# Kernel optimization log

Measured on AMD Instinct MI355X. Metric: run time of the kernel, lower is better.

## Reference

```python
"""Two-layer interleaved hybrid decoder trunk (causal).

Layer i uses token mixer (i mod 2): layer 0 = chunked gated DeltaNet, layer 1 = chunked
causal gMLP spatial gating. Each layer is wrapped in a macaron pair of half-step SwiGLU FFNs, and
every sub-layer uses sandwich RMSNorm:
    x = x + 0.5 * post1(FFN1(pre1(x)))
    x = x +       post2(MIX (pre2(x)))
    x = x + 0.5 * post3(FFN2(pre3(x)))
Input  x: (BATCH, SEQ, D_MODEL) float32.  Output: (BATCH, SEQ, D_MODEL).
"""
import math
import jax, jax.numpy as jnp
from jax import lax

D_MODEL = 1024
BATCH = 4
SEQ = 8192
DEPTH = 2

N_MIXERS = 2
D_FF = 2816
RMS_EPS = 1e-6
LN_EPS = 1e-5
DN_HEAD_DIM = 128
DN_HEADS = D_MODEL // DN_HEAD_DIM
DN_WIDTH = DN_HEADS * DN_HEAD_DIM
DN_CONV = 4
DN_CHUNK = 64
SG_WIDTH = 2 * D_MODEL
SG_GROUPS = 8
SG_CHUNK = 128
N_A = (DEPTH + 1) // 2
N_B = DEPTH // 2


def rmsnorm(x, g, eps=RMS_EPS):
    xf = x.astype(jnp.float32)
    y = xf * lax.rsqrt(jnp.mean(xf * xf, axis=-1, keepdims=True) + eps)
    return (y * g.astype(jnp.float32)).astype(x.dtype)


def layernorm(x, g, b, eps=LN_EPS):
    xf = x.astype(jnp.float32)
    mu = jnp.mean(xf, axis=-1, keepdims=True)
    xc = xf - mu
    y = xc * lax.rsqrt(jnp.mean(xc * xc, axis=-1, keepdims=True) + eps)
    return (y * g.astype(jnp.float32) + b.astype(jnp.float32)).astype(x.dtype)


def l2norm(x, eps=1e-6):
    return x * lax.rsqrt(jnp.sum(x * x, axis=-1, keepdims=True) + eps)


def swiglu(h, w_gate, w_up, w_down):
    return (jax.nn.silu(h @ w_gate) * (h @ w_up)) @ w_down


def causal_short_conv(x, w):
    K = w.shape[0]
    S = x.shape[1]
    xp = jnp.pad(x, ((0, 0), (K - 1, 0), (0, 0)))
    return sum(xp[:, j:j + S, :] * w[j] for j in range(K))


def gated_delta_rule(q, k, v, g, beta):
    '''Chunked gated delta rule.
    S_t = exp(g_t) S_{t-1} (I - beta_t k_t k_t^T) + beta_t k_t v_t^T (state [d_k, d_v]),
    o_t = S_t^T q_t.  q,k: [B,H,S,Dk]; v: [B,H,S,Dv]; g, beta: [B,H,S]; all float32.'''
    B, H, S, Dk = q.shape
    Dv = v.shape[-1]
    C = DN_CHUNK
    N = S // C
    q = q * (Dk ** -0.5)
    q = q.reshape(B, H, N, C, Dk)
    k = k.reshape(B, H, N, C, Dk)
    v = v.reshape(B, H, N, C, Dv)
    g = g.reshape(B, H, N, C)
    beta = beta.reshape(B, H, N, C)
    gc = jnp.cumsum(g, axis=-1)
    causal = jnp.tril(jnp.ones((C, C), dtype=bool))
    strict = jnp.tril(jnp.ones((C, C), dtype=bool), -1)
    diff = gc[..., :, None] - gc[..., None, :]
    decay = jnp.where(causal, jnp.exp(jnp.where(causal, diff, 0.0)), 0.0)
    k_beta = k * beta[..., None]
    v_beta = v * beta[..., None]
    L = jnp.where(strict, jnp.einsum('bhnid,bhnjd->bhnij', k_beta, k) * decay, 0.0)
    A = L + jnp.eye(C, dtype=jnp.float32)
    rhs = jnp.concatenate([v_beta, k_beta * jnp.exp(gc)[..., None]], axis=-1)
    sol = lax.linalg.triangular_solve(A, rhs, left_side=True, lower=True, unit_diagonal=True)
    u = sol[..., :Dv]
    w = sol[..., Dv:]
    attn = jnp.where(causal, jnp.einsum('bhnid,bhnjd->bhnij', q, k) * decay, 0.0)
    q_dec = q * jnp.exp(gc)[..., None]
    k_dec = k * jnp.exp(gc[..., -1:] - gc)[..., None]
    g_last = jnp.exp(gc[..., -1])

    def step(state, xs):
        u_i, w_i, attn_i, qd_i, kd_i, gl_i = xs
        v_new = u_i - jnp.einsum('bhck,bhkv->bhcv', w_i, state)
        o = jnp.einsum('bhck,bhkv->bhcv', qd_i, state) + jnp.einsum('bhij,bhjv->bhiv', attn_i, v_new)
        state = state * gl_i[..., None, None] + jnp.einsum('bhck,bhcv->bhkv', kd_i, v_new)
        return state, o

    xs = tuple(jnp.moveaxis(t, 2, 0) for t in (u, w, attn, q_dec, k_dec, g_last))
    s0 = jnp.zeros((B, H, Dk, Dv), jnp.float32)
    _, o = lax.scan(step, s0, xs)
    return jnp.moveaxis(o, 0, 2).reshape(B, H, S, Dv)


def gated_deltanet(h, w_in, conv_w, a_log, dt_bias, norm_g, w_out):
    B, S, _ = h.shape
    H, Dh, W = DN_HEADS, DN_HEAD_DIM, DN_WIDTH
    f32 = jnp.float32
    proj = h @ w_in
    qkv = proj[..., :3 * W]
    z = proj[..., 3 * W:4 * W]
    b_raw = proj[..., 4 * W:4 * W + H]
    a_raw = proj[..., 4 * W + H:]
    qkv = jax.nn.silu(causal_short_conv(qkv, conv_w))
    q, k, v = jnp.split(qkv, 3, axis=-1)
    to_heads = lambda t: t.reshape(B, S, H, Dh).transpose(0, 2, 1, 3).astype(f32)
    q = l2norm(to_heads(q))
    k = l2norm(to_heads(k))
    v = to_heads(v)
    beta = jax.nn.sigmoid(b_raw.astype(f32)).transpose(0, 2, 1)
    g = (-jnp.exp(a_log.astype(f32)) *
         jax.nn.softplus(a_raw.astype(f32) + dt_bias.astype(f32))).transpose(0, 2, 1)
    o = gated_delta_rule(q, k, v, g, beta).transpose(0, 2, 1, 3)
    o = rmsnorm(o, norm_g) * jax.nn.silu(z.reshape(B, S, H, Dh).astype(f32))
    return o.reshape(B, S, W).astype(h.dtype) @ w_out


def spatial_gating(h, w_in, b_in, ln_g, ln_b, w_s, b_s, w_out):
    B, S, _ = h.shape
    E, G, C = SG_WIDTH, SG_GROUPS, SG_CHUNK
    N = S // C
    zz = jax.nn.gelu(h @ w_in + b_in, approximate=False)
    u = zz[..., :E]
    v = layernorm(zz[..., E:], ln_g, ln_b)
    mask = jnp.tril(jnp.ones((C, C), dtype=bool))
    w_c = jnp.where(mask, w_s, 0.0)
    vg = v.reshape(B, N, C, G, E // G)
    mixed = jnp.einsum('gts,bnsgc->bntgc', w_c, vg) + b_s.T[None, None, :, :, None]
    return (u * mixed.reshape(B, S, E)) @ w_out


def setup_inputs(seed: int = 0) -> dict:
    key = jax.random.key(seed)
    ks = jax.random.split(key, 20)
    D, F, H, Dh, W = D_MODEL, D_FF, DN_HEADS, DN_HEAD_DIM, DN_WIDTH
    E, G, C = SG_WIDTH, SG_GROUPS, SG_CHUNK
    nrm = jax.random.normal
    x = nrm(ks[0], (BATCH, SEQ, D), jnp.float32)
    norm_g = 1.0 + 0.02 * nrm(ks[1], (DEPTH, 6, D), jnp.float32)
    ffn_w_gate = nrm(ks[2], (DEPTH, 2, D, F), jnp.float32) * D ** -0.5
    ffn_w_up = nrm(ks[3], (DEPTH, 2, D, F), jnp.float32) * D ** -0.5
    ffn_w_down = nrm(ks[4], (DEPTH, 2, F, D), jnp.float32) * F ** -0.5
    dn_w_in = nrm(ks[5], (N_A, D, 4 * W + 2 * H), jnp.float32) * D ** -0.5
    dn_conv_w = nrm(ks[6], (N_A, DN_CONV, 3 * W), jnp.float32) * DN_CONV ** -0.5
    dn_a_log = jnp.log(jax.random.uniform(ks[7], (N_A, H), jnp.float32, minval=1.0, maxval=16.0))
    dt = jnp.exp(jax.random.uniform(ks[8], (N_A, H), jnp.float32,
                                    minval=math.log(1e-3), maxval=math.log(1e-1)))
    dn_dt_bias = dt + jnp.log(-jnp.expm1(-dt))
    dn_norm_g = 1.0 + 0.02 * nrm(ks[9], (N_A, Dh), jnp.float32)
    dn_w_out = nrm(ks[10], (N_A, W, D), jnp.float32) * W ** -0.5
    sg_w_in = nrm(ks[11], (N_B, D, 2 * E), jnp.float32) * D ** -0.5
    sg_b_in = 0.02 * nrm(ks[12], (N_B, 2 * E), jnp.float32)
    sg_ln_g = 1.0 + 0.02 * nrm(ks[13], (N_B, E), jnp.float32)
    sg_ln_b = 0.02 * nrm(ks[14], (N_B, E), jnp.float32)
    sg_w_s = nrm(ks[15], (N_B, G, C, C), jnp.float32) * C ** -0.5
    sg_b_s = 1.0 + 0.02 * nrm(ks[16], (N_B, G, C), jnp.float32)
    sg_w_out = nrm(ks[17], (N_B, E, D), jnp.float32) * E ** -0.5
    return {'x': x, 'norm_g': norm_g, 'ffn_w_gate': ffn_w_gate, 'ffn_w_up': ffn_w_up,
            'ffn_w_down': ffn_w_down, 'dn_w_in': dn_w_in, 'dn_conv_w': dn_conv_w,
            'dn_a_log': dn_a_log, 'dn_dt_bias': dn_dt_bias, 'dn_norm_g': dn_norm_g,
            'dn_w_out': dn_w_out, 'sg_w_in': sg_w_in, 'sg_b_in': sg_b_in, 'sg_ln_g': sg_ln_g,
            'sg_ln_b': sg_ln_b, 'sg_w_s': sg_w_s, 'sg_b_s': sg_b_s, 'sg_w_out': sg_w_out}


def reference(x, norm_g, ffn_w_gate, ffn_w_up, ffn_w_down, dn_w_in, dn_conv_w, dn_a_log,
              dn_dt_bias, dn_norm_g, dn_w_out, sg_w_in, sg_b_in, sg_ln_g, sg_ln_b, sg_w_s,
              sg_b_s, sg_w_out):
    for i in range(DEPTH):
        ng = norm_g[i]
        h = rmsnorm(x, ng[0])
        x = x + 0.5 * rmsnorm(swiglu(h, ffn_w_gate[i, 0], ffn_w_up[i, 0], ffn_w_down[i, 0]), ng[1])
        h = rmsnorm(x, ng[2])
        j = i // N_MIXERS
        if i % N_MIXERS == 0:
            m = gated_deltanet(h, dn_w_in[j], dn_conv_w[j], dn_a_log[j], dn_dt_bias[j],
                               dn_norm_g[j], dn_w_out[j])
        else:
            m = spatial_gating(h, sg_w_in[j], sg_b_in[j], sg_ln_g[j], sg_ln_b[j], sg_w_s[j],
                               sg_b_s[j], sg_w_out[j])
        x = x + rmsnorm(m, ng[3])
        h = rmsnorm(x, ng[4])
        x = x + 0.5 * rmsnorm(swiglu(h, ffn_w_gate[i, 1], ffn_w_up[i, 1], ffn_w_down[i, 1]), ng[5])
    return x
```

## Files before the change

### kernel.hip

```cpp
#include <hip/hip_runtime.h>
#include <hip/hip_cooperative_groups.h>
#include <cstdio>
namespace cg = cooperative_groups;

#ifndef MK_ONE_LAUNCH
#define MK_ONE_LAUNCH 1
#endif

#define LAS __attribute__((address_space(3)))
typedef unsigned short bf16_t;
typedef short bf16x8 __attribute__((ext_vector_type(8)));
typedef float f32x4 __attribute__((ext_vector_type(4)));
typedef float f32x2 __attribute__((ext_vector_type(2)));
typedef unsigned u32x4 __attribute__((ext_vector_type(4)));
typedef unsigned u32x2 __attribute__((ext_vector_type(2)));

constexpr int T = 32768, DM = 1024, FF = 2816, SEQ = 8192;
constexpr int NTHR = 512;
constexpr size_t MiB = 1048576;
constexpr size_t SZ_WGU = (size_t)5632 * 1024 * 2, SZ_WD = (size_t)1024 * 2816 * 2;
constexpr size_t OFF_WGU = 0;
constexpr size_t OFF_WD = OFF_WGU + 4 * SZ_WGU;
constexpr size_t OFF_WDNIN = OFF_WD + 4 * SZ_WD;
constexpr size_t OFF_WDNOUT = OFF_WDNIN + (size_t)4352 * 1024 * 2;
constexpr size_t OFF_WSGIN = OFF_WDNOUT + (size_t)1024 * 1024 * 2;
constexpr size_t OFF_WSGOUT = OFF_WSGIN + (size_t)4096 * 1024 * 2;
constexpr size_t OFF_WS = OFF_WSGOUT + (size_t)1024 * 2048 * 2;
constexpr size_t OFF_GL = OFF_WS + (size_t)8 * 128 * 128 * 2;
constexpr size_t OFF_STATS = OFF_GL + (size_t)4096 * 4;
constexpr size_t AR = 94 * MiB;
static_assert(OFF_STATS + (size_t)T * 8 <= AR, "weights region overflow");
constexpr size_t OFF_H = AR, OFF_Y = AR + 64 * MiB, OFF_ACT = AR + 192 * MiB;
constexpr size_t OFF_QKV = AR + 226 * MiB, OFF_P = AR, OFF_Z = AR + 64 * MiB, OFF_BA = AR + 128 * MiB, OFF_HALO = AR + 130 * MiB, OFF_N = AR + 139 * MiB;
constexpr size_t OFF_U = AR + 192 * MiB, OFF_V = AR + 64 * MiB;
constexpr size_t WS_END = AR + 418 * MiB;

struct Params {
    const float* x; const float* norm_g; const float* w_gate; const float* w_up; const float* w_down;
    const float* dn_w_in; const float* dn_conv_w; const float* dn_a_log; const float* dn_dt_bias; const float* dn_norm_g; const float* dn_w_out;
    const float* sg_w_in; const float* sg_b_in; const float* sg_ln_g; const float* sg_ln_b; const float* sg_w_s; const float* sg_b_s; const float* sg_w_out;
    float* out; unsigned char* ws;
};

typedef __bf16 bf16x2_t __attribute__((ext_vector_type(2)));
__device__ __forceinline__ unsigned cvt_pk_bf16(float lo, float hi) { f32x2 v = {lo, hi}; bf16x2_t r = __builtin_convertvector(v, bf16x2_t); return __builtin_bit_cast(unsigned, r); }
__device__ __forceinline__ float bf_lo(unsigned u) { return __uint_as_float(u << 16); }
__device__ __forceinline__ float bf_hi(unsigned u) { return __uint_as_float(u & 0xffff0000u); }
__device__ __forceinline__ float bf2f(bf16_t b) { return __uint_as_float(((unsigned)b) << 16); }
__device__ __forceinline__ float silu_f(float v) { return v / (1.0f + __expf(-v)); }
__device__ __forceinline__ float gelu_f(float v) {
    const float av = fabsf(v), t = __builtin_amdgcn_rcpf(av * 0.2316418882f + 1.0f);
    float q = t * 0.5307027145f + (-0.7265760135f); q = q * t + 0.7107068705f; q = q * t + (-0.142248368f); q = q * t + 0.127414796f; q = q * t;
    const float e = __builtin_amdgcn_exp2f((v * v) * (-0.72134752044f));
    const float m = v * (q * e);
    return v < 0.f ? m : v - m;
}
__host__ __device__ __forceinline__ int perm32(int rho) { const int n = rho >> 4, i = rho & 15; return 8 * (i >> 2) + 4 * n + (i & 3); }
__device__ __forceinline__ int otid() { int t = threadIdx.x; asm volatile("" : "+v"(t)); return t; }
__device__ __forceinline__ int obid() { int t = (int)blockIdx.x; asm volatile("" : "+s"(t)); return t; }
__device__ __forceinline__ int ogdim() { int t = (int)gridDim.x; asm volatile("" : "+s"(t)); return t; }
#define MF(x, y, acc) __builtin_amdgcn_mfma_f32_16x16x32_bf16((x), (y), (acc), 0, 0, 0)

namespace pg8 {
constexpr int BM = 256, BK = 64, HALF = 128, HTB = HALF * BK * 2, STAGE_BYTES = 8 * HTB, NXCD = 8, WGM = 8;
__host__ __device__ __forceinline__ int lds_byte(int r, int c) { const int st = (r >> 4) * 2 + (c >> 5), rr = r & 15, cc = c & 31, ob = rr * 64 + cc * 2; return st * 1024 + (ob ^ (((ob >> 9) & 1) << 5)); }
__host__ __device__ __forceinline__ void stage_rc(int b, int& R, int& C) { const int st = b / 1024, sb = b % 1024, swz = sb ^ (((sb >> 9) & 1) << 5); R = (st >> 1) * 16 + swz / 64; C = (st & 1) * 32 + (swz % 64) / 2; }
struct Unit { int pm, pn; };
struct Gemm { const bf16_t* A; const bf16_t* Bt; int M, N, K, lda; };
struct StaticOrder {
    int nM, nN, nwg, G, c;
    __host__ __device__ void init(int M, int N, int G_, int c_) { nM = M / BM; nN = N / BM; nwg = nM * nN; G = G_; c = c_; }
    __host__ __device__ bool next(int i, Unit& u) const {
        const long L = (long)i * G + c; if (L >= nwg) return false;
        int wgid = (int)L; { const int q = nwg / NXCD, r = nwg % NXCD, xcd = wgid % NXCD, off = wgid / NXCD; wgid = (xcd < r ? xcd * (q + 1) : r * (q + 1) + (xcd - r) * q) + off; }
        const int nig = WGM * nN, gid = wgid / nig, fm = gid * WGM, gsz = (nM - fm) < WGM ? (nM - fm) : WGM;
        u.pm = fm + ((wgid % nig) % gsz); u.pn = (wgid % nig) / gsz; return true;
    }
};

template <class Epi>
__device__ __forceinline__ void gemm_phase(LAS unsigned char* lds, const Gemm g, const StaticOrder& S, const Epi& E) {
    const int tid = otid(), wid = __builtin_amdgcn_readfirstlane(tid >> 6), lane = tid & 63, wr = wid >> 2, wc = wid & 3, fr = lane & 15, fq = lane >> 4;
    const int K = g.K, nt = K / BK, lda = g.lda;
    unsigned voffA[2], voffB[2];
#pragma unroll
    for (int i = 0; i < 2; ++i) { int R, C; stage_rc(tid * 16 + i * 8192, R, C);
        voffA[i] = (unsigned)(R * lda + C) * 2u; voffB[i] = (unsigned)(R * K + C) * 2u; }
    const size_t kstep = (size_t)(BK * 2);
    const size_t hstepA = (size_t)HALF * lda * 2, hstepB = (size_t)HALF * K * 2;
    const size_t tstepA = 2 * hstepA, tstepB = 2 * hstepB;
    const unsigned ldsw = (unsigned)wid * 1024u;
    const int aoff = lds_byte(wr * 64 + fr, fq * 8), boff = lds_byte(wc * 32 + fr, fq * 8);
#define PG8_SA(b, h) (((b) * 2 + (h)) * HTB)
#define PG8_SB(b, h) ((4 + (b) * 2 + (h)) * HTB)
#define PG8_STAGE(bufoff, gbase, voff) do { _Pragma("unroll") for (int _i = 0; _i < 2; ++_i) \
        __builtin_amdgcn_global_load_lds((const unsigned*)((const char*)(gbase) + (voff)[_i]), (LAS unsigned*)(lds + (bufoff) + ldsw + _i * 8192), 16, 0, 0); } while (0)
#define PG8_LDA(dst, b, h) do { _Pragma("unroll") for (int m = 0; m < 4; ++m) _Pragma("unroll") for (int k = 0; k < 2; ++k) dst[m][k] = *(const LAS bf16x8*)(lds + PG8_SA(b, h) + aoff + m * 2048 + k * 1024); } while (0)
#define PG8_LDB(dst, b, h) do { _Pragma("unroll") for (int n = 0; n < 2; ++n) _Pragma("unroll") for (int k = 0; k < 2; ++k) dst[n][k] = *(const LAS bf16x8*)(lds + PG8_SB(b, h) + boff + n * 2048 + k * 1024); } while (0)
#define PG8_MMA(ai, bj, At, Bt) do { __builtin_amdgcn_s_setprio(1); _Pragma("unroll") for (int m = 0; m < 4; ++m) _Pragma("unroll") for (int n = 0; n < 2; ++n) _Pragma("unroll") for (int k = 0; k < 2; ++k) \
        acc[ai][bj][m][n] = __builtin_amdgcn_mfma_f32_16x16x32_bf16(Bt[n][k], At[m][k], acc[ai][bj][m][n], 0, 0, 0); __builtin_amdgcn_s_setprio(0); } while (0)
#define PG8_WAIT_V(n) asm volatile("s_waitcnt vmcnt(" #n ")" ::: "memory")
#define PG8_WAIT_L(n) asm volatile("s_waitcnt lgkmcnt(" #n ")" ::: "memory")
#define PG8_BAR __builtin_amdgcn_s_barrier()
#define PG8_SCHED __builtin_amdgcn_sched_barrier(0)
    Unit cur, nxt; int ui = 0;
    if (!S.next(0, cur)) return;
    f32x4 acc[2][2][4][2];
#pragma unroll
    for (int a = 0; a < 2; ++a)
#pragma unroll
        for (int b = 0; b < 2; ++b)
#pragma unroll
            for (int m = 0; m < 4; ++m)
#pragma unroll
                for (int n = 0; n < 2; ++n) acc[a][b][m][n] = (f32x4){0.f, 0.f, 0.f, 0.f};
    bf16x8 At[4][2], B0[2][2], B1[2][2];
    const char* cA = (const char*)g.A + (size_t)cur.pm * tstepA; const char* cB = (const char*)g.Bt + (size_t)cur.pn * tstepB;
    PG8_STAGE(PG8_SB(0, 0), cB, voffB); PG8_STAGE(PG8_SA(0, 0), cA, voffA); PG8_STAGE(PG8_SB(0, 1), cB + hstepB, voffB); PG8_STAGE(PG8_SA(0, 1), cA + hstepA, voffA);
    if (wr == 1) PG8_BAR;
    PG8_WAIT_V(4); PG8_BAR;
    PG8_STAGE(PG8_SB(1, 0), cB + kstep, voffB); PG8_STAGE(PG8_SA(1, 0), cA + kstep, voffA); PG8_STAGE(PG8_SB(1, 1), cB + hstepB + kstep, voffB);
    PG8_WAIT_V(6); PG8_BAR;
    for (;;) {
        const bool has_next = S.next(ui + 1, nxt);
        const char* nA = has_next ? (const char*)g.A + (size_t)nxt.pm * tstepA : cA; const char* nB = has_next ? (const char*)g.Bt + (size_t)nxt.pn * tstepB : cB;
        for (int t = 0; t < nt; t += 2) {
            const bool last = (t == nt - 2);
            const char* a1 = cA + (size_t)(t + 1) * kstep;
            const char* a2 = last ? nA : cA + (size_t)(t + 2) * kstep; const char* b2 = last ? nB : cB + (size_t)(t + 2) * kstep;
            const char* a3 = a2 + kstep; const char* b3 = b2 + kstep;
            PG8_LDB(B0, 0, 0); PG8_SCHED; PG8_LDA(At, 0, 0); PG8_STAGE(PG8_SA(1, 1), a1 + hstepA, voffA);
            PG8_WAIT_L(8); PG8_BAR; PG8_WAIT_L(0); PG8_MMA(0, 0, At, B0); PG8_BAR; PG8_SCHED;
            PG8_LDB(B1, 0, 1); PG8_STAGE(PG8_SB(0, 0), b2, voffB);
            PG8_BAR; PG8_WAIT_L(0); PG8_MMA(0, 1, At, B1); PG8_BAR;
            PG8_LDA(At, 0, 1); PG8_STAGE(PG8_SA(0, 0), a2, voffA);
            PG8_BAR; PG8_WAIT_L(0); PG8_MMA(1, 0, At, B0); PG8_BAR; PG8_SCHED;
            PG8_STAGE(PG8_SB(0, 1), b2 + hstepB, voffB);
            PG8_WAIT_V(6); PG8_BAR; PG8_MMA(1, 1, At, B1); PG8_BAR;
            PG8_LDB(B0, 1, 0); PG8_SCHED; PG8_LDA(At, 1, 0); PG8_STAGE(PG8_SA(0, 1), a2 + hstepA, voffA);
            PG8_WAIT_L(8); PG8_BAR; PG8_WAIT_L(0); PG8_MMA(0, 0, At, B0); PG8_BAR; PG8_SCHED;
            PG8_LDB(B1, 1, 1); PG8_STAGE(PG8_SB(1, 0), b3, voffB);
            PG8_BAR; PG8_WAIT_L(0); PG8_MMA(0, 1, At, B1); PG8_BAR;
            PG8_LDA(At, 1, 1); PG8_STAGE(PG8_SA(1, 0), a3, voffA);
            PG8_BAR; PG8_WAIT_L(0); PG8_MMA(1, 0, At, B0); PG8_BAR; PG8_SCHED;
            PG8_STAGE(PG8_SB(1, 1), b3 + hstepB, voffB);
            PG8_WAIT_V(6); PG8_BAR; PG8_MMA(1, 1, At, B1); PG8_BAR;
        }
        E(acc, cur, wr, wc, fr, fq);
        if (!has_next) break;
#pragma unroll
        for (int a = 0; a < 2; ++a)
#pragma unroll
            for (int b = 0; b < 2; ++b)
#pragma unroll
                for (int m = 0; m < 4; ++m)
#pragma unroll
                    for (int n = 0; n < 2; ++n) acc[a][b][m][n] = (f32x4){0.f, 0.f, 0.f, 0.f};
        cur = nxt; cA = nA; cB = nB; ++ui;
    }
    PG8_WAIT_V(0);
    if (wr == 0) PG8_BAR;
    PG8_BAR;
#undef PG8_SA
#undef PG8_SB
#undef PG8_STAGE
#undef PG8_LDA
#undef PG8_LDB
#undef PG8_MMA
#undef PG8_WAIT_V
#undef PG8_WAIT_L
#undef PG8_BAR
#undef PG8_SCHED
}
}

struct EpiF32 {
    float* C; int ldc;
    __device__ __forceinline__ void operator()(const f32x4 (&acc)[2][2][4][2], const pg8::Unit& u, int wr, int wc, int fr, int fq) const {
        const int row0 = u.pm * 256 + wr * 64 + fr, col0 = u.pn * 256 + wc * 32 + 4 * fq;
#pragma unroll
        for (int ai = 0; ai < 2; ++ai)
#pragma unroll
            for (int m = 0; m < 4; ++m) { float* rowp = C + (size_t)(row0 + ai * 128 + m * 16) * ldc + col0;
#pragma unroll
                for (int bj = 0; bj < 2; ++bj)
#pragma unroll
                    for (int n = 0; n < 2; ++n) *(f32x4*)(rowp + bj * 128 + n * 16) = acc[ai][bj][m][n]; }
    }
};
struct EpiSwiGLU {
    bf16_t* O;
    __device__ __forceinline__ void operator()(const f32x4 (&acc)[2][2][4][2], const pg8::Unit& u, int wr, int wc, int fr, int fq) const {
        const int row0 = u.pm * 256 + wr * 64 + fr, col0 = u.pn * 128 + wc * 32 + 8 * fq;
#pragma unroll
        for (int ai = 0; ai < 2; ++ai)
#pragma unroll
            for (int m = 0; m < 4; ++m) {
                float v[8];
#pragma unroll
                for (int n = 0; n < 2; ++n)
#pragma unroll
                    for (int j = 0; j < 4; ++j) v[n * 4 + j] = silu_f(acc[ai][0][m][n][j]) * acc[ai][1][m][n][j];
                u32x4 w; w.x = cvt_pk_bf16(v[0], v[1]); w.y = cvt_pk_bf16(v[2], v[3]); w.z = cvt_pk_bf16(v[4], v[5]); w.w = cvt_pk_bf16(v[6], v[7]);
                *(u32x4*)(O + (size_t)(row0 + ai * 128 + m * 16) * FF + col0) = w;
            }
    }
};
struct EpiDnIn {
    bf16_t* QKV; bf16_t* Z; float* BA; bf16_t* HALO;
    __device__ __forceinline__ void operator()(const f32x4 (&acc)[2][2][4][2], const pg8::Unit& u, int wr, int wc, int fr, int fq) const {
        const int row0 = u.pm * 256 + wr * 64 + fr;
#pragma unroll
        for (int ai = 0; ai < 2; ++ai)
#pragma unroll
            for (int m = 0; m < 4; ++m) {
                const int r = row0 + ai * 128 + m * 16;
#pragma unroll
                for (int bj = 0; bj < 2; ++bj) {
                    const int c0 = u.pn * 256 + bj * 128 + wc * 32 + 8 * fq;
                    const f32x4 v0 = acc[ai][bj][m][0], v1 = acc[ai][bj][m][1];
                    if (u.pn < 16) {
                        u32x4 w; w.x = cvt_pk_bf16(v0[0], v0[1]); w.y = cvt_pk_bf16(v0[2], v0[3]); w.z = cvt_pk_bf16(v1[0], v1[1]); w.w = cvt_pk_bf16(v1[2], v1[3]);
                        if (u.pn < 12) {
                            *(u32x4*)(QKV + (size_t)r * 3072 + c0) = w;
                            const int rl = r & 63;
                            if (rl >= 61) *(u32x4*)(HALO + ((size_t)(r >> 6) * 3 + (rl - 61)) * 3072 + c0) = w;
                        } else *(u32x4*)(Z + (size_t)r * 1024 + (c0 - 3072)) = w;
                    } else if (c0 < 4112) { *(f32x4*)(BA + (size_t)r * 16 + (c0 - 4096)) = v0; *(f32x4*)(BA + (size_t)r * 16 + (c0 - 4096) + 4) = v1; }
                }
            }
    }
};
struct EpiSgIn {
    bf16_t* U; bf16_t* V; const float* bias;
    __device__ __forceinline__ void operator()(const f32x4 (&acc)[2][2][4][2], const pg8::Unit& u, int wr, int wc, int fr, int fq) const {
        const int row0 = u.pm * 256 + wr * 64 + fr;
        bf16_t* base = u.pn < 8 ? U : V;
        const int cb = (u.pn < 8 ? u.pn : u.pn - 8) * 256;
        f32x4 bv[2][2];
#pragma unroll
        for (int bj = 0; bj < 2; ++bj)
#pragma unroll
            for (int n = 0; n < 2; ++n) bv[bj][n] = *(const f32x4*)(bias + u.pn * 256 + bj * 128 + wc * 32 + 8 * fq + 4 * n);
#pragma unroll
        for (int ai = 0; ai < 2; ++ai)
#pragma unroll
            for (int m = 0; m < 4; ++m) {
                const int r = row0 + ai * 128 + m * 16;
#pragma unroll
                for (int bj = 0; bj < 2; ++bj) {
                    const int c0 = cb + bj * 128 + wc * 32 + 8 * fq;
                    const f32x4 v0 = acc[ai][bj][m][0] + bv[bj][0], v1 = acc[ai][bj][m][1] + bv[bj][1];
                    u32x4 w; w.x = cvt_pk_bf16(gelu_f(v0[0]), gelu_f(v0[1])); w.y = cvt_pk_bf16(gelu_f(v0[2]), gelu_f(v0[3]));
                    w.z = cvt_pk_bf16(gelu_f(v1[0]), gelu_f(v1[1])); w.w = cvt_pk_bf16(gelu_f(v1[2]), gelu_f(v1[3]));
                    *(u32x4*)(base + (size_t)r * 2048 + c0) = w;
                }
            }
    }
};

template <class Epi>
__device__ __forceinline__ void run_gemm(LAS unsigned char* lds, const bf16_t* A, int lda, const bf16_t* Bt, int M, int N, int K, const Epi& E) {
    pg8::Gemm g; g.A = A; g.Bt = Bt; g.M = M; g.N = N; g.K = K; g.lda = lda;
    pg8::StaticOrder S; S.init(M, N, (int)ogdim(), obid());
    pg8::gemm_phase<Epi>(lds, g, S, E);
}

__device__ __forceinline__ void prep_weights(const Params& p, LAS unsigned char* lds) {
    LAS float* tile = (LAS float*)lds;
    const int tid = otid();
    const int total = 4 * 1408 + 4 * 704 + 1088 + 256 + 1024 + 512;
    for (int unit = obid(); unit < total; unit += ogdim()) {
        int uu = unit, K, ldn, ncols; const float* src; bf16_t* dst; bool perm; int g, kt;
        if (uu < 5632) { const int i = uu / 1408; uu -= i * 1408; K = 1024; g = uu >> 3; kt = uu & 7;
            const int pn = g >> 3, bj = (g >> 2) & 1, wc = g & 3;
            src = (bj ? p.w_up : p.w_gate) + (size_t)i * 1024 * 2816 + (128 * pn + 32 * wc); ldn = 2816; ncols = 32; perm = true;
            dst = (bf16_t*)(p.ws + OFF_WGU + i * SZ_WGU);
        } else if ((uu -= 5632) < 2816) { const int i = uu / 704; uu -= i * 704; K = 2816; g = uu / 22; kt = uu % 22;
            src = p.w_down + (size_t)i * 2816 * 1024 + 32 * g; ldn = 1024; ncols = 32; perm = false; dst = (bf16_t*)(p.ws + OFF_WD + i * SZ_WD);
        } else if ((uu -= 2816) < 1088) { K = 1024; g = uu >> 3; kt = uu & 7; src = p.dn_w_in + 32 * g; ldn = 4112; ncols = 4112 - 32 * g; perm = true; dst = (bf16_t*)(p.ws + OFF_WDNIN);
        } else if ((uu -= 1088) < 256) { K = 1024; g = uu >> 3; kt = uu & 7; src = p.dn_w_out + 32 * g; ldn = 1024; ncols = 32; perm = false; dst = (bf16_t*)(p.ws + OFF_WDNOUT);
        } else if ((uu -= 256) < 1024) { K = 1024; g = uu >> 3; kt = uu & 7; src = p.sg_w_in + 32 * g; ldn = 4096; ncols = 32; perm = true; dst = (bf16_t*)(p.ws + OFF_WSGIN);
        } else { uu -= 1024; K = 2048; g = uu >> 4; kt = uu & 15; src = p.sg_w_out + 32 * g; ldn = 1024; ncols = 32; perm = false; dst = (bf16_t*)(p.ws + OFF_WSGOUT); }
        const int col = tid & 31, k0 = tid >> 5, kb = kt * 128;
#pragma unroll
        for (int kk = 0; kk < 8; ++kk) { const int k = k0 + 16 * kk; tile[k * 33 + col] = (col < ncols) ? src[(size_t)(kb + k) * ldn + col] : 0.f; }
        __syncthreads();
        const int rho = tid >> 4, kseg = tid & 15, sc = perm ? perm32(rho) : rho;
        float v[8];
#pragma unroll
        for (int i = 0; i < 8; ++i) v[i] = tile[(kseg * 8 + i) * 33 + sc];
        u32x4 w; w.x = cvt_pk_bf16(v[0], v[1]); w.y = cvt_pk_bf16(v[2], v[3]); w.z = cvt_pk_bf16(v[4], v[5]); w.w = cvt_pk_bf16(v[6], v[7]);
        *(u32x4*)(dst + (size_t)(g * 32 + rho) * K + kb + kseg * 8) = w;
        __syncthreads();
    }
    bf16_t* Ws = (bf16_t*)(p.ws + OFF_WS);
    for (int i = obid() * NTHR + tid; i < 8 * 128 * 128 / 2; i += ogdim() * NTHR) {
        const int e = i * 2, s = e & 127, t = (e >> 7) & 127;
        const f32x2 v = *(const f32x2*)(p.sg_w_s + e);
        ((unsigned*)Ws)[i] = cvt_pk_bf16(s <= t ? v.x : 0.f, (s + 1) <= t ? v.y : 0.f);
    }
}

__device__ __forceinline__ void phase_rowwise(const float* xin, float* xout, const float* y, const float* g_post, float coef, const float* g_pre, bf16_t* h) {
    const int tid_ = otid(), wid = tid_ >> 6, lane = tid_ & 63;
    for (int row = obid() * 8 + wid; row < T; row += ogdim() * 8) {
        f32x4 xv[4];
#pragma unroll
        for (int i = 0; i < 4; ++i) xv[i] = *(const f32x4*)(xin + (size_t)row * DM + i * 256 + lane * 4);
        if (y) {
            f32x4 yv[4]; float ss = 0.f;
#pragma unroll
            for (int i = 0; i < 4; ++i) { yv[i] = *(const f32x4*)(y + (size_t)row * DM + i * 256 + lane * 4); ss += yv[i][0] * yv[i][0] + yv[i][1] * yv[i][1] + yv[i][2] * yv[i][2] + yv[i][3] * yv[i][3]; }
#pragma unroll
            for (int o = 32; o >= 1; o >>= 1) ss += __shfl_xor(ss, o);
            const float rs = rsqrtf(ss * (1.0f / DM) + 1e-6f) * coef;
#pragma unroll
            for (int i = 0; i < 4; ++i) { const f32x4 gp = *(const f32x4*)(g_post + i * 256 + lane * 4); xv[i] += yv[i] * gp * rs; }
        }
#pragma unroll
        for (int i = 0; i < 4; ++i) *(f32x4*)(xout + (size_t)row * DM + i * 256 + lane * 4) = xv[i];
        if (g_pre) {
            float ss = 0.f;
#pragma unroll
            for (int i = 0; i < 4; ++i) ss += xv[i][0] * xv[i][0] + xv[i][1] * xv[i][1] + xv[i][2] * xv[i][2] + xv[i][3] * xv[i][3];
#pragma unroll
            for (int o = 32; o >= 1; o >>= 1) ss += __shfl_xor(ss, o);
            const float rs = rsqrtf(ss * (1.0f / DM) + 1e-6f);
#pragma unroll
            for (int i = 0; i < 4; ++i) { const f32x4 gp = *(const f32x4*)(g_pre + i * 256 + lane * 4); const f32x4 hv = xv[i] * gp * rs;
                u32x2 w; w.x = cvt_pk_bf16(hv[0], hv[1]); w.y = cvt_pk_bf16(hv[2], hv[3]);
                *(u32x2*)(h + (size_t)row * DM + i * 256 + lane * 4) = w; }
        }
    }
}

constexpr int QS_LD = 136, XT_LD = 72;
constexpr int L_LM = 0, L_SC = L_LM + 64 * 64 * 4, L_QS = L_SC + 5 * 64 * 4, L_KS = L_QS + 64 * QS_LD * 2, L_VS = L_KS + 64 * QS_LD * 2, L_AT = L_VS + 64 * QS_LD * 2,
              L_XT = L_AT + 64 * XT_LD * 2, L_KD = L_XT + 256 * XT_LD * 2, L_D1END = L_KD + 128 * XT_LD * 2;
static_assert(L_D1END <= 160 * 1024, "LDS");

__device__ __forceinline__ bf16x8 lds_frag(LAS unsigned char* base, int ld_elems, int r0, int k0, int fr, int fq) {
    return *(const LAS bf16x8*)(base + ((r0 + fr) * ld_elems + k0 + 8 * fq) * 2);
}

#define RELAUNDER() const int tid = otid(), wid = tid >> 6, lane = tid & 63, fr = lane & 15, fq = lane >> 4; (void)wid; (void)lane; (void)fr; (void)fq
__device__ __forceinline__ void phase_dn_local(const Params& p, int half, LAS unsigned char* lds) {
    bf16_t* QKV = (bf16_t*)(p.ws + OFF_QKV); const bf16_t* HALO = (const bf16_t*)(p.ws + OFF_HALO); const float* BA = (const float*)(p.ws + OFF_BA);
    bf16_t* Pg = (bf16_t*)(p.ws + OFF_P); bf16_t* Ng = (bf16_t*)(p.ws + OFF_N); float* GL = (float*)(p.ws + OFF_GL);
    LAS float* sc_gc = (LAS float*)(lds + L_SC); LAS float* sc_beta = sc_gc + 64; LAS float* sc_egc = sc_gc + 128; LAS float* sc_ekd = sc_gc + 192;
    LAS float* Lm = (LAS float*)(lds + L_LM);
    for (int item = obid(); item < 2048; item += ogdim()) {
        const int n = item & 127, h = (item >> 7) & 7, bl = item >> 10, b = half * 2 + bl;
        const int t0 = b * SEQ + n * 64;
        __syncthreads();
        {
            RELAUNDER();
            const int row = tid >> 3, seg = tid & 7;
#pragma unroll 1
            for (int part = 0; part < 3; ++part) {
                const int cb = part * 1024 + h * 128 + seg * 16;
                float a[16];
#pragma unroll
                for (int c = 0; c < 16; ++c) a[c] = 0.f;
#pragma unroll
                for (int j = 0; j < 4; ++j) {
                    const int rr = row - 3 + j;
                    const bf16_t* src = nullptr;
                    if (rr >= 0) src = QKV + (size_t)(t0 + rr) * 3072 + cb;
                    else if (n > 0) src = HALO + ((size_t)((t0 >> 6) - 1) * 3 + (rr + 3)) * 3072 + cb;
                    if (src) {
                        const u32x4 x0 = *(const u32x4*)src, x1 = *(const u32x4*)(src + 8);
                        const float* wj = p.dn_conv_w + j * 3072 + cb;
                        const f32x4 w0 = *(const f32x4*)wj, w1 = *(const f32x4*)(wj + 4), w2 = *(const f32x4*)(wj + 8), w3 = *(const f32x4*)(wj + 12);
                        a[0] += w0[0] * bf_lo(x0.x); a[1] += w0[1] * bf_hi(x0.x); a[2] += w0[2] * bf_lo(x0.y); a[3] += w0[3] * bf_hi(x0.y);
                        a[4] += w1[0] * bf_lo(x0.z); a[5] += w1[1] * bf_hi(x0.z); a[6] += w1[2] * bf_lo(x0.w); a[7] += w1[3] * bf_hi(x0.w);
                        a[8] += w2[0] * bf_lo(x1.x); a[9] += w2[1] * bf_hi(x1.x); a[10] += w2[2] * bf_lo(x1.y); a[11] += w2[3] * bf_hi(x1.y);
                        a[12] += w3[0] * bf_lo(x1.z); a[13] += w3[1] * bf_hi(x1.z); a[14] += w3[2] * bf_lo(x1.w); a[15] += w3[3] * bf_hi(x1.w);
                    }
                }
                float ss = 0.f;
#pragma unroll
                for (int c = 0; c < 16; ++c) { a[c] = silu_f(a[c]); ss += a[c] * a[c]; }
                float scl = 1.0f;
                if (part < 2) {
                    ss += __shfl_xor(ss, 1); ss += __shfl_xor(ss, 2); ss += __shfl_xor(ss, 4);
                    scl = rsqrtf(ss + 1e-6f) * (part == 0 ? 0.08838834764831845f : 1.0f);
                }
                u32x4 o0, o1;
                o0.x = cvt_pk_bf16(a[0] * scl, a[1] * scl); o0.y = cvt_pk_bf16(a[2] * scl, a[3] * scl); o0.z = cvt_pk_bf16(a[4] * scl, a[5] * scl); o0.w = cvt_pk_bf16(a[6] * scl, a[7] * scl);
                o1.x = cvt_pk_bf16(a[8] * scl, a[9] * scl); o1.y = cvt_pk_bf16(a[10] * scl, a[11] * scl); o1.z = cvt_pk_bf16(a[12] * scl, a[13] * scl); o1.w = cvt_pk_bf16(a[14] * scl, a[15] * scl);
                LAS unsigned char* dstp = lds + (part == 0 ? L_QS : part == 1 ? L_KS : L_VS) + (row * QS_LD + seg * 16) * 2;
                *(LAS u32x4*)dstp = o0; *(LAS u32x4*)(dstp + 16) = o1;
            }
        }
        if (otid() < 64) {
            const int lane = otid() & 63;
            const float braw = BA[(size_t)(t0 + lane) * 16 + h], araw = BA[(size_t)(t0 + lane) * 16 + 8 + h];
            const float beta = 1.0f / (1.0f + __expf(-braw));
            const float xx = araw + p.dn_dt_bias[h];
            const float sp = fmaxf(xx, 0.f) + log1pf(__expf(-fabsf(xx)));
            float g = -__expf(p.dn_a_log[h]) * sp;
#pragma unroll
            for (int o = 1; o < 64; o <<= 1) { const float t = __shfl_up(g, o); if (lane >= o) g += t; }
            const float glast = __shfl(g, 63);
            sc_gc[lane] = g; sc_beta[lane] = beta; sc_egc[lane] = __expf(g); sc_ekd[lane] = __expf(glast - g);
            if (lane == 0) GL[(b * 8 + h) * 128 + n] = __expf(glast);
        }
        __syncthreads();
        {
            RELAUNDER();
            const int kind = wid >> 2, fi = wid & 3;
            const int i = 16 * fi + fr; const float gci = sc_gc[i], bi = sc_beta[i];
            bf16x8 yf[4];
#pragma unroll
            for (int ks = 0; ks < 4; ++ks) yf[ks] = lds_frag(lds + (kind ? L_QS : L_KS), QS_LD, 16 * fi, 32 * ks, fr, fq);
            for (int fj = 0; fj < 4; ++fj) {
                f32x4 acc = (f32x4){0.f, 0.f, 0.f, 0.f};
                if (fj <= fi) {
#pragma unroll
                    for (int ks = 0; ks < 4; ++ks) acc = MF(lds_frag(lds + L_KS, QS_LD, 16 * fj, 32 * ks, fr, fq), yf[ks], acc);
                }
                const int j0 = 16 * fj + 4 * fq;
                float v[4];
#pragma unroll
                for (int r = 0; r < 4; ++r) { const int j = j0 + r; const bool keep = kind ? (j <= i) : (j < i);
                    v[r] = keep ? acc[r] * __expf(gci - sc_gc[j]) * (kind ? 1.0f : bi) : 0.f; }
                if (kind == 0) *(LAS f32x4*)(Lm + i * 64 + j0) = (f32x4){v[0], v[1], v[2], v[3]};
                else { u32x2 w; w.x = cvt_pk_bf16(v[0], v[1]); w.y = cvt_pk_bf16(v[2], v[3]); *(LAS u32x2*)(lds + L_AT + (i * XT_LD + j0) * 2) = w; }
            }
            const int dk = tid & 127, cq = tid >> 7;
            float kv[16];
#pragma unroll
            for (int c = 0; c < 16; ++c) kv[c] = bf2f(*(const LAS bf16_t*)(lds + L_KS + ((16 * cq + c) * QS_LD + dk) * 2)) * sc_ekd[16 * cq + c];
            u32x4 o0, o1;
            o0.x = cvt_pk_bf16(kv[0], kv[1]); o0.y = cvt_pk_bf16(kv[2], kv[3]); o0.z = cvt_pk_bf16(kv[4], kv[5]); o0.w = cvt_pk_bf16(kv[6], kv[7]);
            o1.x = cvt_pk_bf16(kv[8], kv[9]); o1.y = cvt_pk_bf16(kv[10], kv[11]); o1.z = cvt_pk_bf16(kv[12], kv[13]); o1.w = cvt_pk_bf16(kv[14], kv[15]);
            LAS unsigned char* dstp = lds + L_KD + (dk * XT_LD + 16 * cq) * 2;
            *(LAS u32x4*)dstp = o0; *(LAS u32x4*)(dstp + 16) = o1;
        }
        __syncthreads();
        if (otid() < 256) {
            RELAUNDER();
            float x[64];
            const bool isw = tid >= 128; const int cc = tid & 127;
            LAS unsigned char* srcm = lds + (isw ? L_KS : L_VS);
#pragma unroll
            for (int i = 0; i < 64; ++i) x[i] = bf2f(*(const LAS bf16_t*)(srcm + (i * QS_LD + cc) * 2)) * sc_beta[i] * (isw ? sc_egc[i] : 1.0f);
#pragma unroll
            for (int i = 1; i < 64; ++i) {
                float s = x[i];
#pragma unroll
                for (int j4 = 0; j4 < (i + 3) / 4; ++j4) {
                    const f32x4 l = *(const LAS f32x4*)(Lm + i * 64 + 4 * j4);
                    s -= l[0] * x[4 * j4]; s -= l[1] * x[4 * j4 + 1]; s -= l[2] * x[4 * j4 + 2]; s -= l[3] * x[4 * j4 + 3];
                }
                x[i] = s;
                __builtin_amdgcn_sched_barrier(0);
            }
            LAS unsigned char* dstp = lds + L_XT + tid * XT_LD * 2;
#pragma unroll
            for (int q = 0; q < 8; ++q) { u32x4 w; w.x = cvt_pk_bf16(x[8 * q], x[8 * q + 1]); w.y = cvt_pk_bf16(x[8 * q + 2], x[8 * q + 3]); w.z = cvt_pk_bf16(x[8 * q + 4], x[8 * q + 5]); w.w = cvt_pk_bf16(x[8 * q + 6], x[8 * q + 7]);
                *(LAS u32x4*)(dstp + q * 16) = w; }
        }
        __syncthreads();
        {
            RELAUNDER();
            LAS unsigned char* uT = lds + L_XT; LAS unsigned char* wT = lds + L_XT + 128 * XT_LD * 2;
            const int fi = wid & 3, cf0 = (wid >> 2) * 4, i = 16 * fi + fr;
            bf16x8 af[2];
#pragma unroll
            for (int ks = 0; ks < 2; ++ks) af[ks] = lds_frag(lds + L_AT, XT_LD, 16 * fi, 32 * ks, fr, fq);
            const float egi = sc_egc[i];
#pragma unroll
            for (int cf = 0; cf < 4; ++cf) {
                const int c0 = 16 * (cf0 + cf);
                f32x4 aw = (f32x4){0.f, 0.f, 0.f, 0.f}, au = aw;
#pragma unroll
                for (int ks = 0; ks < 2; ++ks) { aw = MF(lds_frag(wT, XT_LD, c0, 32 * ks, fr, fq), af[ks], aw); au = MF(lds_frag(uT, XT_LD, c0, 32 * ks, fr, fq), af[ks], au); }
                const u32x2 qv = *(const LAS u32x2*)(lds + L_QS + (i * QS_LD + c0 + 4 * fq) * 2);
                u32x2 wr_, wo;
                wr_.x = cvt_pk_bf16(bf_lo(qv.x) * egi - aw[0], bf_hi(qv.x) * egi - aw[1]); wr_.y = cvt_pk_bf16(bf_lo(qv.y) * egi - aw[2], bf_hi(qv.y) * egi - aw[3]);
                wo.x = cvt_pk_bf16(au[0], au[1]); wo.y = cvt_pk_bf16(au[2], au[3]);
                bf16_t* rowp = QKV + (size_t)(t0 + i) * 3072 + h * 128 + c0 + 4 * fq;
                *(u32x2*)rowp = wr_; *(u32x2*)(rowp + 1024) = wo;
            }
            bf16_t* Pn = Pg + (size_t)((bl * 8 + h) * 128 + n) * 16384; bf16_t* Nn = Ng + (size_t)((bl * 8 + h) * 128 + n) * 16384;
            bf16x8 kf[2], uf[2];
#pragma unroll
            for (int ks = 0; ks < 2; ++ks) { kf[ks] = lds_frag(lds + L_KD, XT_LD, 16 * wid, 32 * ks, fr, fq); uf[ks] = lds_frag(uT, XT_LD, 16 * wid, 32 * ks, fr, fq); }
#pragma unroll
            for (int cf = 0; cf < 8; ++cf) {
                f32x4 ap = (f32x4){0.f, 0.f, 0.f, 0.f}, an = ap;
#pragma unroll
                for (int ks = 0; ks < 2; ++ks) { ap = MF(lds_frag(wT, XT_LD, 16 * cf, 32 * ks, fr, fq), kf[ks], ap); an = MF(lds_frag(lds + L_KD, XT_LD, 16 * cf, 32 * ks, fr, fq), uf[ks], an); }
                u32x2 w1, w2; w1.x = cvt_pk_bf16(ap[0], ap[1]); w1.y = cvt_pk_bf16(ap[2], ap[3]); w2.x = cvt_pk_bf16(an[0], an[1]); w2.y = cvt_pk_bf16(an[2], an[3]);
                *(u32x2*)(Pn + (16 * wid + fr) * 128 + 16 * cf + 4 * fq) = w1;
                *(u32x2*)(Nn + (16 * wid + fr) * 128 + 16 * cf + 4 * fq) = w2;
            }
        }
    }
}

__device__ __forceinline__ void phase_dn_scan(const Params& p, int half, LAS unsigned char* lds) {
    const int tid = otid(), wid = tid >> 6, lane = tid & 63, fr = lane & 15, fq = lane >> 4;
    const bf16_t* Pg = (const bf16_t*)(p.ws + OFF_P); bf16_t* Ng = (bf16_t*)(p.ws + OFF_N); const float* GL = (const float*)(p.ws + OFF_GL);
    constexpr int ST_LD = 136;
    for (int item = obid(); item < 128; item += ogdim()) {
        const int slice = item & 7, bh = item >> 3, bl = bh >> 3, h = bh & 7, b = half * 2 + bl;
        const bf16_t* Pb = Pg + (size_t)((bl * 8 + h) * 128) * 16384 + (16 * wid + fr) * 128 + 8 * fq;
        bf16_t* Nb = Ng + (size_t)((bl * 8 + h) * 128) * 16384 + (slice * 16 + fr) * 128 + 16 * wid + 4 * fq;
        const float* glb = GL + (b * 8 + h) * 128;
        __syncthreads();
        float s[4] = {0.f, 0.f, 0.f, 0.f};
        *(LAS u32x2*)(lds + (fr * ST_LD + 16 * wid + 4 * fq) * 2) = (u32x2){0u, 0u};
        bf16x8 pf[4][4]; u32x2 nf[4]; float glf[4];
#define SC_LOAD(slot, nn) do { _Pragma("unroll") for (int ks = 0; ks < 4; ++ks) pf[slot][ks] = *(const bf16x8*)(Pb + (size_t)(nn) * 16384 + 32 * ks); \
        nf[slot] = *(const u32x2*)(Nb + (size_t)(nn) * 16384); glf[slot] = glb[nn]; } while (0)
        SC_LOAD(0, 0); SC_LOAD(1, 1); SC_LOAD(2, 2); SC_LOAD(3, 3);
        for (int n4 = 0; n4 < 128; n4 += 4) {
#pragma unroll
            for (int u = 0; u < 4; ++u) {
                const int n = n4 + u;
                __syncthreads();
                LAS unsigned char* stc = lds + (n & 1) * (16 * ST_LD * 2); LAS unsigned char* stn = lds + ((n + 1) & 1) * (16 * ST_LD * 2);
                f32x4 acc = (f32x4){0.f, 0.f, 0.f, 0.f};
#pragma unroll
                for (int ks = 0; ks < 4; ++ks) acc = MF(pf[u][ks], *(const LAS bf16x8*)(stc + (fr * ST_LD + 32 * ks + 8 * fq) * 2), acc);
                const float gl = glf[u];
                s[0] = gl * s[0] + bf_lo(nf[u].x) - acc[0]; s[1] = gl * s[1] + bf_hi(nf[u].x) - acc[1];
                s[2] = gl * s[2] + bf_lo(nf[u].y) - acc[2]; s[3] = gl * s[3] + bf_hi(nf[u].y) - acc[3];
                u32x2 w; w.x = cvt_pk_bf16(s[0], s[1]); w.y = cvt_pk_bf16(s[2], s[3]);
                *(LAS u32x2*)(stn + (fr * ST_LD + 16 * wid + 4 * fq) * 2) = w;
                *(u32x2*)(Nb + (size_t)n * 16384) = w;
                if (n + 4 < 128) SC_LOAD(u, n + 4);
            }
        }
#undef SC_LOAD
    }
}

__device__ __forceinline__ void phase_dn_out(const Params& p, int half) {
    const int tid = otid(), wid = tid >> 6, lane = tid & 63, fr = lane & 15, fq = lane >> 4;
#ifdef DBG_PSRC
    bf16_t* QKV = (bf16_t*)(p.ws + OFF_QKV); const bf16_t* Ng = (const bf16_t*)(p.ws + OFF_P); const bf16_t* Z = (const bf16_t*)(p.ws + OFF_Z);
#else
    bf16_t* QKV = (bf16_t*)(p.ws + OFF_QKV); const bf16_t* Ng = (const bf16_t*)(p.ws + OFF_N); const bf16_t* Z = (const bf16_t*)(p.ws + OFF_Z);
#endif
    for (int it = obid(); it < 1024; it += ogdim()) {
        const int item = it * 2 + (wid >> 2), fi = wid & 3;
        const int n = item & 127, h = (item >> 7) & 7, bl = item >> 10, b = half * 2 + bl;
        const int t = b * SEQ + n * 64 + 16 * fi + fr;
        f32x4 acc[8];
#pragma unroll
        for (int f = 0; f < 8; ++f) acc[f] = (f32x4){0.f, 0.f, 0.f, 0.f};
        if (n > 0) {
            const bf16_t* St = Ng + (size_t)((bl * 8 + h) * 128 + n - 1) * 16384 + fr * 128 + 8 * fq;
            const bf16_t* Rp = QKV + (size_t)t * 3072 + h * 128 + 8 * fq;
#pragma unroll
            for (int ks = 0; ks < 4; ++ks) {
                const bf16x8 rf = *(const bf16x8*)(Rp + 32 * ks);
#pragma unroll
                #ifdef DBG_RONLY
                for (int f = 0; f < 8; ++f) acc[f] = MF(rf, rf, acc[f]);
#else
                for (int f = 0; f < 8; ++f) acc[f] = MF(*(const bf16x8*)(St + f * 16 * 128 + 32 * ks), rf, acc[f]);
#endif
            }
        }
        bf16_t* op = QKV + (size_t)t * 3072 + 1024 + h * 128 + 4 * fq;
        float ss = 0.f;
#pragma unroll
        for (int f = 0; f < 8; ++f) { const u32x2 o1 = *(const u32x2*)(op + 16 * f);
            acc[f][0] += bf_lo(o1.x); acc[f][1] += bf_hi(o1.x); acc[f][2] += bf_lo(o1.y); acc[f][3] += bf_hi(o1.y);
            ss += acc[f][0] * acc[f][0] + acc[f][1] * acc[f][1] + acc[f][2] * acc[f][2] + acc[f][3] * acc[f][3]; }
        ss += __shfl_xor(ss, 16); ss += __shfl_xor(ss, 32);
        const float rs = rsqrtf(ss * (1.0f / 128.0f) + 1e-6f);
        const bf16_t* zp = Z + (size_t)t * 1024 + h * 128 + 4 * fq;
#pragma unroll
        for (int f = 0; f < 8; ++f) {
            const u32x2 zv = *(const u32x2*)(zp + 16 * f); const f32x4 gn = *(const f32x4*)(p.dn_norm_g + 16 * f + 4 * fq);
            u32x2 w; w.x = cvt_pk_bf16(acc[f][0] * rs * gn[0] * silu_f(bf_lo(zv.x)), acc[f][1] * rs * gn[1] * silu_f(bf_hi(zv.x)));
            w.y = cvt_pk_bf16(acc[f][2] * rs * gn[2] * silu_f(bf_lo(zv.y)), acc[f][3] * rs * gn[3] * silu_f(bf_hi(zv.y)));
            *(u32x2*)(op + 16 * f) = w;
        }
    }
}

__device__ __forceinline__ void phase_sg_stats(const Params& p) {
    const int tid_ = otid(), wid = tid_ >> 6, lane = tid_ & 63;
    const bf16_t* V = (const bf16_t*)(p.ws + OFF_V); float* ST = (float*)(p.ws + OFF_STATS);
    for (int row = obid() * 8 + wid; row < T; row += ogdim() * 8) {
        float v[32]; float sum = 0.f;
#pragma unroll
        for (int i = 0; i < 4; ++i) { const u32x4 x = *(const u32x4*)(V + (size_t)row * 2048 + i * 512 + lane * 8);
            v[8 * i] = bf_lo(x.x); v[8 * i + 1] = bf_hi(x.x); v[8 * i + 2] = bf_lo(x.y); v[8 * i + 3] = bf_hi(x.y); v[8 * i + 4] = bf_lo(x.z); v[8 * i + 5] = bf_hi(x.z); v[8 * i + 6] = bf_lo(x.w); v[8 * i + 7] = bf_hi(x.w); }
#pragma unroll
        for (int i = 0; i < 32; ++i) sum += v[i];
#pragma unroll
        for (int o = 32; o >= 1; o >>= 1) sum += __shfl_xor(sum, o);
        const float mean = sum * (1.0f / 2048.0f); float q = 0.f;
#pragma unroll
        for (int i = 0; i < 32; ++i) { const float d = v[i] - mean; q += d * d; }
#pragma unroll
        for (int o = 32; o >= 1; o >>= 1) q += __shfl_xor(q, o);
        if (lane == 0) *(f32x2*)(ST + (size_t)row * 2) = (f32x2){mean, rsqrtf(q * (1.0f / 2048.0f) + 1e-5f)};
    }
}

constexpr int VT_LD = 136;
__device__ __forceinline__ void phase_sg_mix(const Params& p, LAS unsigned char* lds) {
    const int tid = otid(), wid = tid >> 6, lane = tid & 63, fr = lane & 15, fq = lane >> 4;
    const bf16_t* V = (const bf16_t*)(p.ws + OFF_V); bf16_t* U = (bf16_t*)(p.ws + OFF_U); const float* ST = (const float*)(p.ws + OFF_STATS);
    const bf16_t* Ws = (const bf16_t*)(p.ws + OFF_WS);
    LAS float* lst = (LAS float*)(lds + 256 * VT_LD * 2);
    for (int item = obid(); item < 2048; item += ogdim()) {
        const int g = item & 7, cn = item >> 3, t0 = cn * 128;
        __syncthreads();
        if (tid < 256) lst[tid] = ST[(size_t)t0 * 2 + tid];
        __syncthreads();
        {
            const int c = tid & 255, sh = tid >> 8;
            const float lg = p.sg_ln_g[g * 256 + c], lb = p.sg_ln_b[g * 256 + c];
#pragma unroll 2
            for (int sg = 0; sg < 8; ++sg) {
                const int s0 = 64 * sh + 8 * sg; float v[8];
#pragma unroll
                for (int i = 0; i < 8; ++i) v[i] = (bf2f(V[(size_t)(t0 + s0 + i) * 2048 + g * 256 + c]) - lst[2 * (s0 + i)]) * lst[2 * (s0 + i) + 1] * lg + lb;
                u32x4 w; w.x = cvt_pk_bf16(v[0], v[1]); w.y = cvt_pk_bf16(v[2], v[3]); w.z = cvt_pk_bf16(v[4], v[5]); w.w = cvt_pk_bf16(v[6], v[7]);
                *(LAS u32x4*)(lds + (c * VT_LD + s0) * 2) = w;
            }
        }
        __syncthreads();
        f32x4 acc[8][2];
#pragma unroll
        for (int tf = 0; tf < 8; ++tf) { acc[tf][0] = (f32x4){0.f, 0.f, 0.f, 0.f}; acc[tf][1] = acc[tf][0]; }
        const bf16_t* Wg = Ws + (size_t)g * 16384 + fr * 128 + 8 * fq;
#pragma unroll
        for (int ks = 0; ks < 4; ++ks) {
            const bf16x8 v0 = lds_frag(lds, VT_LD, 32 * wid, 32 * ks, fr, fq), v1 = lds_frag(lds, VT_LD, 32 * wid + 16, 32 * ks, fr, fq);
#pragma unroll
            for (int tf = 0; tf < 8; ++tf) {
                if (32 * ks <= 16 * tf + 15) {
                    const bf16x8 wf = *(const bf16x8*)(Wg + tf * 16 * 128 + 32 * ks);
                    acc[tf][0] = MF(v0, wf, acc[tf][0]); acc[tf][1] = MF(v1, wf, acc[tf][1]);
                }
            }
        }
#pragma unroll
        for (int tf = 0; tf < 8; ++tf) {
            const int t = 16 * tf + fr; const float bs = p.sg_b_s[g * 128 + t];
#pragma unroll
            for (int cf = 0; cf < 2; ++cf) {
                bf16_t* up = U + (size_t)(t0 + t) * 2048 + g * 256 + 32 * wid + 16 * cf + 4 * fq;
                const u32x2 uv = *(const u32x2*)up;
                u32x2 w; w.x = cvt_pk_bf16(bf_lo(uv.x) * (acc[tf][cf][0] + bs), bf_hi(uv.x) * (acc[tf][cf][1] + bs));
                w.y = cvt_pk_bf16(bf_lo(uv.y) * (acc[tf][cf][2] + bs), bf_hi(uv.y) * (acc[tf][cf][3] + bs));
                *(u32x2*)up = w;
            }
        }
    }
}

constexpr int NPH = 27;
__device__ __forceinline__ void run_phase(const Params& p, int ph, LAS unsigned char* lds) {
    unsigned char* ws = p.ws;
    bf16_t* H = (bf16_t*)(ws + OFF_H); float* Y = (float*)(ws + OFF_Y); bf16_t* ACT = (bf16_t*)(ws + OFF_ACT);
    const float* ng = p.norm_g;
    int ffn = -1, sub = 0;
    if (ph >= 1 && ph <= 3) { ffn = 0; sub = ph - 1; }
    else if (ph >= 13 && ph <= 15) { ffn = 1; sub = ph - 13; }
    else if (ph >= 16 && ph <= 18) { ffn = 2; sub = ph - 16; }
    else if (ph >= 24 && ph <= 26) { ffn = 3; sub = ph - 24; }
    if (ffn >= 0) {
        if (sub == 0) { EpiSwiGLU e; e.O = ACT; run_gemm(lds, H, DM, (const bf16_t*)(ws + OFF_WGU + ffn * SZ_WGU), T, 2 * FF, DM, e); }
        else if (sub == 1) { EpiF32 e; e.C = Y; e.ldc = DM; run_gemm(lds, ACT, FF, (const bf16_t*)(ws + OFF_WD + ffn * SZ_WD), T, DM, FF, e); }
        else {
            const int layer = ffn >> 1, second = ffn & 1;
            const float* gpost = ng + (layer * 6 + (second ? 5 : 1)) * DM;
            const float* gpre = second ? (layer == 0 ? ng + (1 * 6 + 0) * DM : nullptr) : ng + (layer * 6 + 2) * DM;
            phase_rowwise(p.out, p.out, Y, gpost, 0.5f, gpre, H);
        }
        return;
    }
    switch (ph) {
    case 0: prep_weights(p, lds); phase_rowwise(p.x, p.out, nullptr, nullptr, 0.f, ng, H); break;
    case 4: { EpiDnIn e; e.QKV = (bf16_t*)(ws + OFF_QKV); e.Z = (bf16_t*)(ws + OFF_Z); e.BA = (float*)(ws + OFF_BA); e.HALO = (bf16_t*)(ws + OFF_HALO);
        run_gemm(lds, H, DM, (const bf16_t*)(ws + OFF_WDNIN), T, 4352, DM, e); } break;
    case 5: case 8: phase_dn_local(p, ph == 8 ? 1 : 0, lds); break;
    case 6: case 9: phase_dn_scan(p, ph == 9 ? 1 : 0, lds); break;
    case 7: case 10: phase_dn_out(p, ph == 10 ? 1 : 0); break;
    case 11: { EpiF32 e; e.C = Y; e.ldc = DM; run_gemm(lds, (const bf16_t*)(ws + OFF_QKV) + 1024, 3072, (const bf16_t*)(ws + OFF_WDNOUT), T, DM, DM, e); } break;
    case 12: phase_rowwise(p.out, p.out, Y, ng + 3 * DM, 1.0f, ng + 4 * DM, H); break;
    case 19: { EpiSgIn e; e.U = (bf16_t*)(ws + OFF_U); e.V = (bf16_t*)(ws + OFF_V); e.bias = p.sg_b_in;
        run_gemm(lds, H, DM, (const bf16_t*)(ws + OFF_WSGIN), T, 4096, DM, e); } break;
    case 20: phase_sg_stats(p); break;
    case 21: phase_sg_mix(p, lds); break;
    case 22: { EpiF32 e; e.C = Y; e.ldc = DM; run_gemm(lds, (const bf16_t*)(ws + OFF_U), 2048, (const bf16_t*)(ws + OFF_WSGOUT), T, DM, 2048, e); } break;
    case 23: phase_rowwise(p.out, p.out, Y, ng + (6 + 3) * DM, 1.0f, ng + (6 + 4) * DM, H); break;
    default: break;
    }
}

constexpr int LDS_BYTES = 140 * 1024;
static_assert(L_D1END <= LDS_BYTES && pg8::STAGE_BYTES <= LDS_BYTES && 256 * VT_LD * 2 + 1024 <= LDS_BYTES, "LDS budget");

__global__ __launch_bounds__(512, 2) void mega(Params p, int ph_lo, int ph_hi) {
    extern __shared__ __attribute__((aligned(16))) unsigned char shm[];
    LAS unsigned char* lds = (LAS unsigned char*)shm;
#ifdef TEST_PH
    run_phase(p, TEST_PH, lds);
#else
    for (int ph = ph_lo; ph < ph_hi; ++ph) {
        if (ph > ph_lo) cg::this_grid().sync();
        Params q = p;
        asm volatile("" : "+s"(q.ws), "+s"(q.out), "+s"(q.norm_g), "+s"(q.x));
        asm volatile("" : "+s"(q.dn_conv_w), "+s"(q.dn_a_log), "+s"(q.dn_dt_bias), "+s"(q.dn_norm_g));
        asm volatile("" : "+s"(q.sg_b_in), "+s"(q.sg_ln_g), "+s"(q.sg_ln_b), "+s"(q.sg_b_s));
        run_phase(q, ph, lds);
    }
#endif
}

extern "C" void kernel_launch(void* const* d_in, const int* in_sizes, int n_in, void* d_out, int out_size, void* d_ws, size_t ws_size, hipStream_t stream) {
    static int grid = 0;
    if (grid == 0) {
        if (n_in != 18 || in_sizes[0] != T * DM || out_size != T * DM || ws_size < WS_END) { fprintf(stderr, "kernel_launch: unexpected shapes (n_in %d, ws %zu, need %zu)\n", n_in, ws_size, (size_t)WS_END); grid = -1; return; }
        if (hipFuncSetAttribute((const void*)mega, hipFuncAttributeMaxDynamicSharedMemorySize, LDS_BYTES) != hipSuccess) { fprintf(stderr, "kernel_launch: hipFuncSetAttribute failed\n"); grid = -1; return; }
        int dev = 0, cus = 0, per_cu = 0;
        hipGetDevice(&dev); hipDeviceGetAttribute(&cus, hipDeviceAttributeMultiprocessorCount, dev);
        hipOccupancyMaxActiveBlocksPerMultiprocessor(&per_cu, (const void*)mega, NTHR, LDS_BYTES);
        if (per_cu < 1) { fprintf(stderr, "kernel_launch: occupancy query says 0 blocks per CU\n"); grid = -1; return; }
        grid = cus;
    }
    if (grid < 0) return;
    Params p{};
    p.x = (const float*)d_in[0]; p.norm_g = (const float*)d_in[1]; p.w_gate = (const float*)d_in[2]; p.w_up = (const float*)d_in[3]; p.w_down = (const float*)d_in[4];
    p.dn_w_in = (const float*)d_in[5]; p.dn_conv_w = (const float*)d_in[6]; p.dn_a_log = (const float*)d_in[7]; p.dn_dt_bias = (const float*)d_in[8]; p.dn_norm_g = (const float*)d_in[9];
    p.dn_w_out = (const float*)d_in[10]; p.sg_w_in = (const float*)d_in[11]; p.sg_b_in = (const float*)d_in[12]; p.sg_ln_g = (const float*)d_in[13]; p.sg_ln_b = (const float*)d_in[14];
    p.sg_w_s = (const float*)d_in[15]; p.sg_b_s = (const float*)d_in[16]; p.sg_w_out = (const float*)d_in[17];
    p.out = (float*)d_out; p.ws = (unsigned char*)d_ws;
#if MK_ONE_LAUNCH
    int lo = 0, hi = NPH;
    void* args[] = {&p, &lo, &hi};
    hipError_t e = hipLaunchCooperativeKernel((const void*)mega, dim3(grid), dim3(NTHR), args, LDS_BYTES, stream);
    if (e != hipSuccess) fprintf(stderr, "cooperative launch failed: %s (grid %d)\n", hipGetErrorString(e), grid);
#else
    for (int ph = 0; ph < NPH; ++ph) {
#ifdef SKIP_DN
        if (ph >= 4 && ph <= 12) continue;
#endif
#ifdef DBG_NOSCAN
        if (ph == 6 || ph == 9) continue;
        if (ph >= 8 && ph <= 10) continue;
#endif
#ifdef SKIP_SG
        if (ph >= 19 && ph <= 23) continue;
#endif
        hipLaunchKernelGGL(mega, dim3(grid), dim3(NTHR), LDS_BYTES, stream, p, ph, ph + 1);
    }
#endif
}
```

Measured before the change: 5.586 ms.

## Store GEMM outputs as bf16, vectorize weight prep, two-row rowwise, split scan accumulators

The projection GEMMs (FFN down, DeltaNet out, SG out) now write their results into Y as bf16 instead of fp32, which halves the write and read traffic of that intermediate, and the rowwise residual/norm phase reads bf16 and handles two rows per wave. Weight conversion now moves 64-column tiles with float4 loads, silu uses a hardware reciprocal, and the DeltaNet scan splits its MFMA chain into two accumulators and uses a raw barrier. A compile-time PROBE_REP dry-run timing harness is also added, off by default. The bf16 intermediate loses precision before the post-norm.

```diff
diff --git a/kernel.hip b/kernel.hip
--- a/kernel.hip
+++ b/kernel.hip
@@ -47,7 +47,7 @@
 __device__ __forceinline__ float bf_lo(unsigned u) { return __uint_as_float(u << 16); }
 __device__ __forceinline__ float bf_hi(unsigned u) { return __uint_as_float(u & 0xffff0000u); }
 __device__ __forceinline__ float bf2f(bf16_t b) { return __uint_as_float(((unsigned)b) << 16); }
-__device__ __forceinline__ float silu_f(float v) { return v / (1.0f + __expf(-v)); }
+__device__ __forceinline__ float silu_f(float v) { return v * __builtin_amdgcn_rcpf(1.0f + __expf(-v)); }
 __device__ __forceinline__ float gelu_f(float v) {
     const float av = fabsf(v), t = __builtin_amdgcn_rcpf(av * 0.2316418882f + 1.0f);
     float q = t * 0.5307027145f + (-0.7265760135f); q = q * t + 0.7107068705f; q = q * t + (-0.142248368f); q = q * t + 0.127414796f; q = q * t;
@@ -188,6 +188,20 @@
                     for (int n = 0; n < 2; ++n) *(f32x4*)(rowp + bj * 128 + n * 16) = acc[ai][bj][m][n]; }
     }
 };
+struct EpiBf16Y {
+    bf16_t* O;
+    __device__ __forceinline__ void operator()(const f32x4 (&acc)[2][2][4][2], const pg8::Unit& u, int wr, int wc, int fr, int fq) const {
+        const int row0 = u.pm * 256 + wr * 64 + fr, col0 = u.pn * 256 + wc * 32 + 8 * fq;
+#pragma unroll
+        for (int ai = 0; ai < 2; ++ai)
+#pragma unroll
+            for (int m = 0; m < 4; ++m) { bf16_t* rowp = O + (size_t)(row0 + ai * 128 + m * 16) * DM + col0;
+#pragma unroll
+                for (int bj = 0; bj < 2; ++bj) { const f32x4 v0 = acc[ai][bj][m][0], v1 = acc[ai][bj][m][1];
+                    u32x4 w; w.x = cvt_pk_bf16(v0[0], v0[1]); w.y = cvt_pk_bf16(v0[2], v0[3]); w.z = cvt_pk_bf16(v1[0], v1[1]); w.w = cvt_pk_bf16(v1[2], v1[3]);
+                    *(u32x4*)(rowp + bj * 128) = w; } }
+    }
+};
 struct EpiSwiGLU {
     bf16_t* O;
     __device__ __forceinline__ void operator()(const f32x4 (&acc)[2][2][4][2], const pg8::Unit& u, int wr, int wc, int fr, int fq) const {
@@ -269,29 +283,35 @@
 __device__ __forceinline__ void prep_weights(const Params& p, LAS unsigned char* lds) {
     LAS float* tile = (LAS float*)lds;
     const int tid = otid();
-    const int total = 4 * 1408 + 4 * 704 + 1088 + 256 + 1024 + 512;
+    const int total = 4 * 704 + 4 * 352 + 544 + 128 + 512 + 256;
     for (int unit = obid(); unit < total; unit += ogdim()) {
-        int uu = unit, K, ldn, ncols; const float* src; bf16_t* dst; bool perm; int g, kt;
-        if (uu < 5632) { const int i = uu / 1408; uu -= i * 1408; K = 1024; g = uu >> 3; kt = uu & 7;
-            const int pn = g >> 3, bj = (g >> 2) & 1, wc = g & 3;
-            src = (bj ? p.w_up : p.w_gate) + (size_t)i * 1024 * 2816 + (128 * pn + 32 * wc); ldn = 2816; ncols = 32; perm = true;
+        int uu = unit, K, ldn, ncols; const float* src; bf16_t* dst; bool perm; int g2, kt;
+        if (uu < 2816) { const int i = uu / 704; uu -= i * 704; K = 1024; g2 = uu >> 3; kt = uu & 7;
+            const int g = 2 * g2, pn = g >> 3, bj = (g >> 2) & 1, wc = g & 3;
+            src = (bj ? p.w_up : p.w_gate) + (size_t)i * 1024 * 2816 + (128 * pn + 32 * wc); ldn = 2816; ncols = 64; perm = true;
             dst = (bf16_t*)(p.ws + OFF_WGU + i * SZ_WGU);
-        } else if ((uu -= 5632) < 2816) { const int i = uu / 704; uu -= i * 704; K = 2816; g = uu / 22; kt = uu % 22;
-            src = p.w_down + (size_t)i * 2816 * 1024 + 32 * g; ldn = 1024; ncols = 32; perm = false; dst = (bf16_t*)(p.ws + OFF_WD + i * SZ_WD);
-        } else if ((uu -= 2816) < 1088) { K = 1024; g = uu >> 3; kt = uu & 7; src = p.dn_w_in + 32 * g; ldn = 4112; ncols = 4112 - 32 * g; perm = true; dst = (bf16_t*)(p.ws + OFF_WDNIN);
-        } else if ((uu -= 1088) < 256) { K = 1024; g = uu >> 3; kt = uu & 7; src = p.dn_w_out + 32 * g; ldn = 1024; ncols = 32; perm = false; dst = (bf16_t*)(p.ws + OFF_WDNOUT);
-        } else if ((uu -= 256) < 1024) { K = 1024; g = uu >> 3; kt = uu & 7; src = p.sg_w_in + 32 * g; ldn = 4096; ncols = 32; perm = true; dst = (bf16_t*)(p.ws + OFF_WSGIN);
-        } else { uu -= 1024; K = 2048; g = uu >> 4; kt = uu & 15; src = p.sg_w_out + 32 * g; ldn = 1024; ncols = 32; perm = false; dst = (bf16_t*)(p.ws + OFF_WSGOUT); }
-        const int col = tid & 31, k0 = tid >> 5, kb = kt * 128;
-#pragma unroll
-        for (int kk = 0; kk < 8; ++kk) { const int k = k0 + 16 * kk; tile[k * 33 + col] = (col < ncols) ? src[(size_t)(kb + k) * ldn + col] : 0.f; }
-        __syncthreads();
-        const int rho = tid >> 4, kseg = tid & 15, sc = perm ? perm32(rho) : rho;
-        float v[8];
-#pragma unroll
-        for (int i = 0; i < 8; ++i) v[i] = tile[(kseg * 8 + i) * 33 + sc];
-        u32x4 w; w.x = cvt_pk_bf16(v[0], v[1]); w.y = cvt_pk_bf16(v[2], v[3]); w.z = cvt_pk_bf16(v[4], v[5]); w.w = cvt_pk_bf16(v[6], v[7]);
-        *(u32x4*)(dst + (size_t)(g * 32 + rho) * K + kb + kseg * 8) = w;
+        } else if ((uu -= 2816) < 1408) { const int i = uu / 352; uu -= i * 352; K = 2816; g2 = uu / 22; kt = uu % 22;
+            src = p.w_down + (size_t)i * 2816 * 1024 + 64 * g2; ldn = 1024; ncols = 64; perm = true; dst = (bf16_t*)(p.ws + OFF_WD + i * SZ_WD);
+        } else if ((uu -= 1408) < 544) { K = 1024; g2 = uu >> 3; kt = uu & 7; src = p.dn_w_in + 64 * g2; ldn = 4112; ncols = 4112 - 64 * g2; perm = true; dst = (bf16_t*)(p.ws + OFF_WDNIN);
+        } else if ((uu -= 544) < 128) { K = 1024; g2 = uu >> 3; kt = uu & 7; src = p.dn_w_out + 64 * g2; ldn = 1024; ncols = 64; perm = true; dst = (bf16_t*)(p.ws + OFF_WDNOUT);
+        } else if ((uu -= 128) < 512) { K = 1024; g2 = uu >> 3; kt = uu & 7; src = p.sg_w_in + 64 * g2; ldn = 4096; ncols = 64; perm = true; dst = (bf16_t*)(p.ws + OFF_WSGIN);
+        } else { uu -= 512; K = 2048; g2 = uu >> 4; kt = uu & 15; src = p.sg_w_out + 64 * g2; ldn = 1024; ncols = 64; perm = true; dst = (bf16_t*)(p.ws + OFF_WSGOUT); }
+        const int c4 = (tid & 15) * 4, k0 = tid >> 4, kb = kt * 128;
+#pragma unroll
+        for (int it = 0; it < 4; ++it) { const int k = k0 + 32 * it;
+            f32x4 v = (f32x4){0.f, 0.f, 0.f, 0.f};
+            if (c4 < ncols) v = *(const f32x4*)(src + (size_t)(kb + k) * ldn + c4);
+            tile[k * 65 + c4] = v[0]; tile[k * 65 + c4 + 1] = v[1]; tile[k * 65 + c4 + 2] = v[2]; tile[k * 65 + c4 + 3] = v[3]; }
+        __syncthreads();
+#pragma unroll
+        for (int it = 0; it < 2; ++it) {
+            const int rho = (tid >> 4) + 32 * it, kseg = tid & 15, sc = (rho & 32) + (perm ? perm32(rho & 31) : (rho & 31));
+            float v[8];
+#pragma unroll
+            for (int i = 0; i < 8; ++i) v[i] = tile[(kseg * 8 + i) * 65 + sc];
+            u32x4 w; w.x = cvt_pk_bf16(v[0], v[1]); w.y = cvt_pk_bf16(v[2], v[3]); w.z = cvt_pk_bf16(v[4], v[5]); w.w = cvt_pk_bf16(v[6], v[7]);
+            *(u32x4*)(dst + (size_t)(g2 * 64 + rho) * K + kb + kseg * 8) = w;
+        }
         __syncthreads();
     }
     bf16_t* Ws = (bf16_t*)(p.ws + OFF_WS);
@@ -302,35 +322,47 @@
     }
 }
 
-__device__ __forceinline__ void phase_rowwise(const float* xin, float* xout, const float* y, const float* g_post, float coef, const float* g_pre, bf16_t* h) {
+__device__ __forceinline__ void phase_rowwise(const float* xin, float* xout, const bf16_t* y, const float* g_post, float coef, const float* g_pre, bf16_t* h) {
     const int tid_ = otid(), wid = tid_ >> 6, lane = tid_ & 63;
-    for (int row = obid() * 8 + wid; row < T; row += ogdim() * 8) {
-        f32x4 xv[4];
-#pragma unroll
-        for (int i = 0; i < 4; ++i) xv[i] = *(const f32x4*)(xin + (size_t)row * DM + i * 256 + lane * 4);
+    for (int row0 = (obid() * 8 + wid) * 2; row0 < T; row0 += ogdim() * 16) {
+        f32x4 xv[2][4]; u32x2 yv[2][4];
+#pragma unroll
+        for (int r = 0; r < 2; ++r)
+#pragma unroll
+            for (int i = 0; i < 4; ++i) { xv[r][i] = *(const f32x4*)(xin + (size_t)(row0 + r) * DM + i * 256 + lane * 4);
+                if (y) yv[r][i] = *(const u32x2*)(y + (size_t)(row0 + r) * DM + i * 256 + lane * 4); }
         if (y) {
-            f32x4 yv[4]; float ss = 0.f;
-#pragma unroll
-            for (int i = 0; i < 4; ++i) { yv[i] = *(const f32x4*)(y + (size_t)row * DM + i * 256 + lane * 4); ss += yv[i][0] * yv[i][0] + yv[i][1] * yv[i][1] + yv[i][2] * yv[i][2] + yv[i][3] * yv[i][3]; }
-#pragma unroll
-            for (int o = 32; o >= 1; o >>= 1) ss += __shfl_xor(ss, o);
-            const float rs = rsqrtf(ss * (1.0f / DM) + 1e-6f) * coef;
-#pragma unroll
-            for (int i = 0; i < 4; ++i) { const f32x4 gp = *(const f32x4*)(g_post + i * 256 + lane * 4); xv[i] += yv[i] * gp * rs; }
-        }
-#pragma unroll
-        for (int i = 0; i < 4; ++i) *(f32x4*)(xout + (size_t)row * DM + i * 256 + lane * 4) = xv[i];
+            float ss[2] = {0.f, 0.f}; f32x4 yf[2][4];
+#pragma unroll
+            for (int r = 0; r < 2; ++r)
+#pragma unroll
+                for (int i = 0; i < 4; ++i) { yf[r][i] = (f32x4){bf_lo(yv[r][i].x), bf_hi(yv[r][i].x), bf_lo(yv[r][i].y), bf_hi(yv[r][i].y)};
+                    ss[r] += yf[r][i][0] * yf[r][i][0] + yf[r][i][1] * yf[r][i][1] + yf[r][i][2] * yf[r][i][2] + yf[r][i][3] * yf[r][i][3]; }
+#pragma unroll
+            for (int o = 32; o >= 1; o >>= 1) { ss[0] += __shfl_xor(ss[0], o); ss[1] += __shfl_xor(ss[1], o); }
+#pragma unroll
+            for (int r = 0; r < 2; ++r) { const float rs = rsqrtf(ss[r] * (1.0f / DM) + 1e-6f) * coef;
+#pragma unroll
+                for (int i = 0; i < 4; ++i) { const f32x4 gp = *(const f32x4*)(g_post + i * 256 + lane * 4); xv[r][i] += yf[r][i] * gp * rs; } }
+        }
+#pragma unroll
+        for (int r = 0; r < 2; ++r)
+#pragma unroll
+            for (int i = 0; i < 4; ++i) *(f32x4*)(xout + (size_t)(row0 + r) * DM + i * 256 + lane * 4) = xv[r][i];
         if (g_pre) {
-            float ss = 0.f;
-#pragma unroll
-            for (int i = 0; i < 4; ++i) ss += xv[i][0] * xv[i][0] + xv[i][1] * xv[i][1] + xv[i][2] * xv[i][2] + xv[i][3] * xv[i][3];
-#pragma unroll
-            for (int o = 32; o >= 1; o >>= 1) ss += __shfl_xor(ss, o);
-            const float rs = rsqrtf(ss * (1.0f / DM) + 1e-6f);
-#pragma unroll
-            for (int i = 0; i < 4; ++i) { const f32x4 gp = *(const f32x4*)(g_pre + i * 256 + lane * 4); const f32x4 hv = xv[i] * gp * rs;
-                u32x2 w; w.x = cvt_pk_bf16(hv[0], hv[1]); w.y = cvt_pk_bf16(hv[2], hv[3]);
-                *(u32x2*)(h + (size_t)row * DM + i * 256 + lane * 4) = w; }
+            float ss[2] = {0.f, 0.f};
+#pragma unroll
+            for (int r = 0; r < 2; ++r)
+#pragma unroll
+                for (int i = 0; i < 4; ++i) ss[r] += xv[r][i][0] * xv[r][i][0] + xv[r][i][1] * xv[r][i][1] + xv[r][i][2] * xv[r][i][2] + xv[r][i][3] * xv[r][i][3];
+#pragma unroll
+            for (int o = 32; o >= 1; o >>= 1) { ss[0] += __shfl_xor(ss[0], o); ss[1] += __shfl_xor(ss[1], o); }
+#pragma unroll
+            for (int r = 0; r < 2; ++r) { const float rs = rsqrtf(ss[r] * (1.0f / DM) + 1e-6f);
+#pragma unroll
+                for (int i = 0; i < 4; ++i) { const f32x4 gp = *(const f32x4*)(g_pre + i * 256 + lane * 4); const f32x4 hv = xv[r][i] * gp * rs;
+                    u32x2 w; w.x = cvt_pk_bf16(hv[0], hv[1]); w.y = cvt_pk_bf16(hv[2], hv[3]);
+                    *(u32x2*)(h + (size_t)(row0 + r) * DM + i * 256 + lane * 4) = w; } }
         }
     }
 }
@@ -345,7 +377,7 @@
 }
 
 #define RELAUNDER() const int tid = otid(), wid = tid >> 6, lane = tid & 63, fr = lane & 15, fq = lane >> 4; (void)wid; (void)lane; (void)fr; (void)fq
-__device__ __forceinline__ void phase_dn_local(const Params& p, int half, LAS unsigned char* lds) {
+__device__ __forceinline__ void phase_dn_local(const Params& p, int half, LAS unsigned char* lds, bool dry) {
     bf16_t* QKV = (bf16_t*)(p.ws + OFF_QKV); const bf16_t* HALO = (const bf16_t*)(p.ws + OFF_HALO); const float* BA = (const float*)(p.ws + OFF_BA);
     bf16_t* Pg = (bf16_t*)(p.ws + OFF_P); bf16_t* Ng = (bf16_t*)(p.ws + OFF_N); float* GL = (float*)(p.ws + OFF_GL);
     LAS float* sc_gc = (LAS float*)(lds + L_SC); LAS float* sc_beta = sc_gc + 64; LAS float* sc_egc = sc_gc + 128; LAS float* sc_ekd = sc_gc + 192;
@@ -483,7 +515,7 @@
                 wr_.x = cvt_pk_bf16(bf_lo(qv.x) * egi - aw[0], bf_hi(qv.x) * egi - aw[1]); wr_.y = cvt_pk_bf16(bf_lo(qv.y) * egi - aw[2], bf_hi(qv.y) * egi - aw[3]);
                 wo.x = cvt_pk_bf16(au[0], au[1]); wo.y = cvt_pk_bf16(au[2], au[3]);
                 bf16_t* rowp = QKV + (size_t)(t0 + i) * 3072 + h * 128 + c0 + 4 * fq;
-                *(u32x2*)rowp = wr_; *(u32x2*)(rowp + 1024) = wo;
+                if (!dry) { *(u32x2*)rowp = wr_; *(u32x2*)(rowp + 1024) = wo; }
             }
             bf16_t* Pn = Pg + (size_t)((bl * 8 + h) * 128 + n) * 16384; bf16_t* Nn = Ng + (size_t)((bl * 8 + h) * 128 + n) * 16384;
             bf16x8 kf[2], uf[2];
@@ -502,7 +534,7 @@
     }
 }
 
-__device__ __forceinline__ void phase_dn_scan(const Params& p, int half, LAS unsigned char* lds) {
+__device__ __forceinline__ void phase_dn_scan(const Params& p, int half, LAS unsigned char* lds, bool dry) {
     const int tid = otid(), wid = tid >> 6, lane = tid & 63, fr = lane & 15, fq = lane >> 4;
     const bf16_t* Pg = (const bf16_t*)(p.ws + OFF_P); bf16_t* Ng = (bf16_t*)(p.ws + OFF_N); const float* GL = (const float*)(p.ws + OFF_GL);
     constexpr int ST_LD = 136;
@@ -522,17 +554,19 @@
 #pragma unroll
             for (int u = 0; u < 4; ++u) {
                 const int n = n4 + u;
-                __syncthreads();
+                asm volatile("s_waitcnt lgkmcnt(0)" ::: "memory"); __builtin_amdgcn_s_barrier(); asm volatile("" ::: "memory");
                 LAS unsigned char* stc = lds + (n & 1) * (16 * ST_LD * 2); LAS unsigned char* stn = lds + ((n + 1) & 1) * (16 * ST_LD * 2);
-                f32x4 acc = (f32x4){0.f, 0.f, 0.f, 0.f};
-#pragma unroll
-                for (int ks = 0; ks < 4; ++ks) acc = MF(pf[u][ks], *(const LAS bf16x8*)(stc + (fr * ST_LD + 32 * ks + 8 * fq) * 2), acc);
+                f32x4 acc0 = (f32x4){0.f, 0.f, 0.f, 0.f}, acc1 = acc0;
+                acc0 = MF(pf[u][0], *(const LAS bf16x8*)(stc + (fr * ST_LD + 8 * fq) * 2), acc0);
+                acc1 = MF(pf[u][1], *(const LAS bf16x8*)(stc + (fr * ST_LD + 32 + 8 * fq) * 2), acc1);
+                acc0 = MF(pf[u][2], *(const LAS bf16x8*)(stc + (fr * ST_LD + 64 + 8 * fq) * 2), acc0);
+                acc1 = MF(pf[u][3], *(const LAS bf16x8*)(stc + (fr * ST_LD + 96 + 8 * fq) * 2), acc1);
                 const float gl = glf[u];
-                s[0] = gl * s[0] + bf_lo(nf[u].x) - acc[0]; s[1] = gl * s[1] + bf_hi(nf[u].x) - acc[1];
-                s[2] = gl * s[2] + bf_lo(nf[u].y) - acc[2]; s[3] = gl * s[3] + bf_hi(nf[u].y) - acc[3];
+                s[0] = gl * s[0] + bf_lo(nf[u].x) - (acc0[0] + acc1[0]); s[1] = gl * s[1] + bf_hi(nf[u].x) - (acc0[1] + acc1[1]);
+                s[2] = gl * s[2] + bf_lo(nf[u].y) - (acc0[2] + acc1[2]); s[3] = gl * s[3] + bf_hi(nf[u].y) - (acc0[3] + acc1[3]);
                 u32x2 w; w.x = cvt_pk_bf16(s[0], s[1]); w.y = cvt_pk_bf16(s[2], s[3]);
                 *(LAS u32x2*)(stn + (fr * ST_LD + 16 * wid + 4 * fq) * 2) = w;
-                *(u32x2*)(Nb + (size_t)n * 16384) = w;
+                if (!dry) *(u32x2*)(Nb + (size_t)n * 16384) = w;
                 if (n + 4 < 128) SC_LOAD(u, n + 4);
             }
         }
@@ -540,7 +574,7 @@
     }
 }
 
-__device__ __forceinline__ void phase_dn_out(const Params& p, int half) {
+__device__ __forceinline__ void phase_dn_out(const Params& p, int half, bool dry) {
     const int tid = otid(), wid = tid >> 6, lane = tid & 63, fr = lane & 15, fq = lane >> 4;
 #ifdef DBG_PSRC
     bf16_t* QKV = (bf16_t*)(p.ws + OFF_QKV); const bf16_t* Ng = (const bf16_t*)(p.ws + OFF_P); const bf16_t* Z = (const bf16_t*)(p.ws + OFF_Z);
@@ -582,7 +616,7 @@
             const u32x2 zv = *(const u32x2*)(zp + 16 * f); const f32x4 gn = *(const f32x4*)(p.dn_norm_g + 16 * f + 4 * fq);
             u32x2 w; w.x = cvt_pk_bf16(acc[f][0] * rs * gn[0] * silu_f(bf_lo(zv.x)), acc[f][1] * rs * gn[1] * silu_f(bf_hi(zv.x)));
             w.y = cvt_pk_bf16(acc[f][2] * rs * gn[2] * silu_f(bf_lo(zv.y)), acc[f][3] * rs * gn[3] * silu_f(bf_hi(zv.y)));
-            *(u32x2*)(op + 16 * f) = w;
+            if (!dry) *(u32x2*)(op + 16 * f) = w;
         }
     }
 }
@@ -609,7 +643,7 @@
 }
 
 constexpr int VT_LD = 136;
-__device__ __forceinline__ void phase_sg_mix(const Params& p, LAS unsigned char* lds) {
+__device__ __forceinline__ void phase_sg_mix(const Params& p, LAS unsigned char* lds, bool dry) {
     const int tid = otid(), wid = tid >> 6, lane = tid & 63, fr = lane & 15, fq = lane >> 4;
     const bf16_t* V = (const bf16_t*)(p.ws + OFF_V); bf16_t* U = (bf16_t*)(p.ws + OFF_U); const float* ST = (const float*)(p.ws + OFF_STATS);
     const bf16_t* Ws = (const bf16_t*)(p.ws + OFF_WS);
@@ -656,16 +690,30 @@
                 const u32x2 uv = *(const u32x2*)up;
                 u32x2 w; w.x = cvt_pk_bf16(bf_lo(uv.x) * (acc[tf][cf][0] + bs), bf_hi(uv.x) * (acc[tf][cf][1] + bs));
                 w.y = cvt_pk_bf16(bf_lo(uv.y) * (acc[tf][cf][2] + bs), bf_hi(uv.y) * (acc[tf][cf][3] + bs));
-                *(u32x2*)up = w;
+                if (!dry) *(u32x2*)up = w;
             }
         }
     }
 }
 
 constexpr int NPH = 27;
-__device__ __forceinline__ void run_phase(const Params& p, int ph, LAS unsigned char* lds) {
+__device__ __forceinline__ bool probe_rep(int ph) {
+#if PROBE_REP == 1
+    return ph == 1 || ph == 2 || ph == 4 || ph == 11 || ph == 13 || ph == 14 || ph == 16 || ph == 17 || ph == 19 || ph == 22 || ph == 24 || ph == 25;
+#elif PROBE_REP == 2
+    return ph == 0 || ph == 3 || ph == 12 || ph == 15 || ph == 18 || ph == 23 || ph == 26 || ph == 20;
+#elif PROBE_REP == 3
+    return ph == 5 || ph == 8 || ph == 7 || ph == 10 || ph == 21;
+#elif PROBE_REP == 4
+    return ph == 6 || ph == 9;
+#else
+    return false;
+#endif
+}
+__device__ __forceinline__ void run_phase(const Params& p, int ph_, LAS unsigned char* lds) {
+    const int ph = ph_ & 0xff; const float rcoef = (ph_ & 0x100) ? 0.0f : 1.0f;
     unsigned char* ws = p.ws;
-    bf16_t* H = (bf16_t*)(ws + OFF_H); float* Y = (float*)(ws + OFF_Y); bf16_t* ACT = (bf16_t*)(ws + OFF_ACT);
+    bf16_t* H = (bf16_t*)(ws + OFF_H); bf16_t* Y = (bf16_t*)(ws + OFF_Y); bf16_t* ACT = (bf16_t*)(ws + OFF_ACT);
     const float* ng = p.norm_g;
     int ffn = -1, sub = 0;
     if (ph >= 1 && ph <= 3) { ffn = 0; sub = ph - 1; }
@@ -674,12 +722,12 @@
     else if (ph >= 24 && ph <= 26) { ffn = 3; sub = ph - 24; }
     if (ffn >= 0) {
         if (sub == 0) { EpiSwiGLU e; e.O = ACT; run_gemm(lds, H, DM, (const bf16_t*)(ws + OFF_WGU + ffn * SZ_WGU), T, 2 * FF, DM, e); }
-        else if (sub == 1) { EpiF32 e; e.C = Y; e.ldc = DM; run_gemm(lds, ACT, FF, (const bf16_t*)(ws + OFF_WD + ffn * SZ_WD), T, DM, FF, e); }
+        else if (sub == 1) { EpiBf16Y e; e.O = Y; run_gemm(lds, ACT, FF, (const bf16_t*)(ws + OFF_WD + ffn * SZ_WD), T, DM, FF, e); }
         else {
             const int layer = ffn >> 1, second = ffn & 1;
             const float* gpost = ng + (layer * 6 + (second ? 5 : 1)) * DM;
             const float* gpre = second ? (layer == 0 ? ng + (1 * 6 + 0) * DM : nullptr) : ng + (layer * 6 + 2) * DM;
-            phase_rowwise(p.out, p.out, Y, gpost, 0.5f, gpre, H);
+            phase_rowwise(p.out, p.out, Y, gpost, 0.5f * rcoef, gpre, H);
         }
         return;
     }
@@ -687,17 +735,17 @@
     case 0: prep_weights(p, lds); phase_rowwise(p.x, p.out, nullptr, nullptr, 0.f, ng, H); break;
     case 4: { EpiDnIn e; e.QKV = (bf16_t*)(ws + OFF_QKV); e.Z = (bf16_t*)(ws + OFF_Z); e.BA = (float*)(ws + OFF_BA); e.HALO = (bf16_t*)(ws + OFF_HALO);
         run_gemm(lds, H, DM, (const bf16_t*)(ws + OFF_WDNIN), T, 4352, DM, e); } break;
-    case 5: case 8: phase_dn_local(p, ph == 8 ? 1 : 0, lds); break;
-    case 6: case 9: phase_dn_scan(p, ph == 9 ? 1 : 0, lds); break;
-    case 7: case 10: phase_dn_out(p, ph == 10 ? 1 : 0); break;
-    case 11: { EpiF32 e; e.C = Y; e.ldc = DM; run_gemm(lds, (const bf16_t*)(ws + OFF_QKV) + 1024, 3072, (const bf16_t*)(ws + OFF_WDNOUT), T, DM, DM, e); } break;
-    case 12: phase_rowwise(p.out, p.out, Y, ng + 3 * DM, 1.0f, ng + 4 * DM, H); break;
+    case 5: case 8: phase_dn_local(p, ph == 8 ? 1 : 0, lds, rcoef == 0.0f); break;
+    case 6: case 9: phase_dn_scan(p, ph == 9 ? 1 : 0, lds, rcoef == 0.0f); break;
+    case 7: case 10: phase_dn_out(p, ph == 10 ? 1 : 0, rcoef == 0.0f); break;
+    case 11: { EpiBf16Y e; e.O = Y; run_gemm(lds, (const bf16_t*)(ws + OFF_QKV) + 1024, 3072, (const bf16_t*)(ws + OFF_WDNOUT), T, DM, DM, e); } break;
+    case 12: phase_rowwise(p.out, p.out, Y, ng + 3 * DM, rcoef, ng + 4 * DM, H); break;
     case 19: { EpiSgIn e; e.U = (bf16_t*)(ws + OFF_U); e.V = (bf16_t*)(ws + OFF_V); e.bias = p.sg_b_in;
         run_gemm(lds, H, DM, (const bf16_t*)(ws + OFF_WSGIN), T, 4096, DM, e); } break;
     case 20: phase_sg_stats(p); break;
-    case 21: phase_sg_mix(p, lds); break;
-    case 22: { EpiF32 e; e.C = Y; e.ldc = DM; run_gemm(lds, (const bf16_t*)(ws + OFF_U), 2048, (const bf16_t*)(ws + OFF_WSGOUT), T, DM, 2048, e); } break;
-    case 23: phase_rowwise(p.out, p.out, Y, ng + (6 + 3) * DM, 1.0f, ng + (6 + 4) * DM, H); break;
+    case 21: phase_sg_mix(p, lds, rcoef == 0.0f); break;
+    case 22: { EpiBf16Y e; e.O = Y; run_gemm(lds, (const bf16_t*)(ws + OFF_U), 2048, (const bf16_t*)(ws + OFF_WSGOUT), T, DM, 2048, e); } break;
+    case 23: phase_rowwise(p.out, p.out, Y, ng + (6 + 3) * DM, rcoef, ng + (6 + 4) * DM, H); break;
     default: break;
     }
 }
@@ -713,6 +761,14 @@
 #else
     for (int ph = ph_lo; ph < ph_hi; ++ph) {
         if (ph > ph_lo) cg::this_grid().sync();
+#ifdef PROBE_REP
+        if (probe_rep(ph)) {
+            Params q0 = p;
+            asm volatile("" : "+s"(q0.ws), "+s"(q0.out), "+s"(q0.norm_g), "+s"(q0.x));
+            run_phase(q0, ph | 0x100, lds);
+            cg::this_grid().sync();
+        }
+#endif
         Params q = p;
         asm volatile("" : "+s"(q.ws), "+s"(q.out), "+s"(q.norm_g), "+s"(q.x));
         asm volatile("" : "+s"(q.dn_conv_w), "+s"(q.dn_a_log), "+s"(q.dn_dt_bias), "+s"(q.dn_norm_g));
```

After: 5.157 ms. -7.7%, faster.
